# Kernel optimization log

Hardware: AMD Instinct MI355X
Metric: run time of the kernel (lower is better)

Reference implementation:

```python
"""One inference step of a hybrid decoder trunk (RetNet retention || HGRN2 gated linear recurrence, gated merge, SwiGLU FFN).

Each layer:  h = RMSNorm(x);  one combined input projection h @ w_in whose columns are partitioned into
  retention q,k (RET_HEADS x RET_DK), v and swish gate (RET_HEADS x RET_DV),
  HGRN2 query, forget logits (HG_HEADS x HG_DK), input and output gate (HG_HEADS x HG_DV),
  two per-channel merge-gate logits (D_MODEL each).
  Retention (rotary q/k, per-head decay gamma_h = 1 - 2^(-5-h), chunkwise recurrent form) -> per-head RMSNorm -> swish gate -> w_ret_out (to D_MODEL).
  HGRN2 (f = lb + (1-lb) sigmoid(z), S_t = diag(f_t) S_{t-1} + (1-f_t) i_t^T, o_t = S_t^T q_t, chunkwise form) -> per-head RMSNorm -> swish gate -> w_hgrn_out (to D_MODEL).
  merged = sigmoid(g_a) * y_ret + sigmoid(g_b) * y_hgrn;  x = x + merged @ w_out
  x = x + SwiGLU(RMSNorm(x));  final RMSNorm after the trunk.

Inputs:
  x_prompt   (BATCH, SEQ, D_MODEL)          new sequences, positions 0..SEQ-1
  x_sample   (DEC_BATCH, DEC_SEQ, D_MODEL)  new tokens at positions PAST_LEN..PAST_LEN+DEC_SEQ-1
  state_ret  (DEPTH, DEC_BATCH, RET_HEADS, RET_DK, RET_DV)  retention state after PAST_LEN tokens
  state_hgrn (DEPTH, DEC_BATCH, HG_HEADS, HG_DK, HG_DV)     HGRN2 state after PAST_LEN tokens
  weights stacked along a leading DEPTH axis.
Outputs (tuple):
  y_prompt          (BATCH, SEQ, D_MODEL)
  y_sample          (DEC_BATCH, DEC_SEQ, D_MODEL)
  state_ret_prompt  (DEPTH, BATCH, RET_HEADS, RET_DK, RET_DV)
  state_hgrn_prompt (DEPTH, BATCH, HG_HEADS, HG_DK, HG_DV)
  state_ret_sample  (DEPTH, DEC_BATCH, RET_HEADS, RET_DK, RET_DV)
  state_hgrn_sample (DEPTH, DEC_BATCH, HG_HEADS, HG_DK, HG_DV)
"""
import math
import jax, jax.numpy as jnp
from jax import lax
import numpy as np

D_MODEL = 2048
BATCH = 4
SEQ = 2048
DEPTH = 1
DEC_BATCH = 128
DEC_SEQ = 1
PAST_LEN = 16384

RET_HEADS = 8
RET_DK = 128
RET_DV = 256
RET_QK = RET_HEADS * RET_DK
RET_V = RET_HEADS * RET_DV
RET_CHUNK = 128
ROPE_BASE = 10000.0
HG_HEADS = 8
HG_DK = 128
HG_DV = 128
HG_K = HG_HEADS * HG_DK
HG_V = HG_HEADS * HG_DV
HG_CHUNK = 16
D_FF = -(-8 * D_MODEL // (3 * 256)) * 256
EPS = 1e-6

IN_SIZES = [RET_QK, RET_QK, RET_V, RET_V, HG_K, HG_K, HG_V, HG_V, D_MODEL, D_MODEL]
IN_TOTAL = int(sum(IN_SIZES))
IN_OFFSETS = [int(o) for o in np.cumsum(IN_SIZES)[:-1]]


def rms_norm(x, g):
    xf = x.astype(jnp.float32)
    y = xf * lax.rsqrt(jnp.mean(xf * xf, axis=-1, keepdims=True) + EPS)
    return (y * g.astype(jnp.float32)).astype(x.dtype)


def head_rms(o):
    return o * lax.rsqrt(jnp.mean(o * o, axis=-1, keepdims=True) + EPS)


def to_heads(a, n_heads):
    B, T, _ = a.shape
    return a.reshape(B, T, n_heads, -1).transpose(0, 2, 1, 3).astype(jnp.float32)


def from_heads(a):
    B, H, T, d = a.shape
    return a.transpose(0, 2, 1, 3).reshape(B, T, H * d)


def rotary(x, pos):
    half = x.shape[-1] // 2
    inv_freq = ROPE_BASE ** (-jnp.arange(half, dtype=jnp.float32) / half)
    ang = pos.astype(jnp.float32)[:, None] * inv_freq[None, :]
    cos, sin = jnp.cos(ang), jnp.sin(ang)
    x1, x2 = x[..., :half], x[..., half:]
    return jnp.concatenate([x1 * cos - x2 * sin, x2 * cos + x1 * sin], axis=-1)


def split_chunks(a, n_chunks, c):
    B, H, T, d = a.shape
    return a.reshape(B, H, n_chunks, c, d).transpose(2, 0, 1, 3, 4)


def merge_chunks(a):
    N, B, H, C, d = a.shape
    return a.transpose(1, 2, 0, 3, 4).reshape(B, H, N * C, d)


def retention_chunkwise(q, k, v, s0, log_gamma):
    '''o_n = sum_{m<=n} gamma^(n-m) (q_n . k_m) v_m + carried state; q,k (B,H,T,dk), v (B,H,T,dv), s0 (B,H,dk,dv).'''
    B, H, T, _ = q.shape
    C = math.gcd(T, RET_CHUNK)
    N = T // C
    idx = jnp.arange(C, dtype=jnp.float32)
    diff = idx[:, None] - idx[None, :]
    lg = log_gamma[:, None, None]
    decay_mask = jnp.where(diff >= 0, jnp.exp(jnp.maximum(diff, 0.0) * lg), 0.0)
    q_decay = jnp.exp((idx + 1.0)[None, :] * log_gamma[:, None])[..., None]
    k_decay = jnp.exp((C - 1.0 - idx)[None, :] * log_gamma[:, None])[..., None]
    chunk_decay = jnp.exp(C * log_gamma)[:, None, None]

    def step(S, blk):
        qc, kc, vc = blk
        scores = jnp.einsum('bhnd,bhmd->bhnm', qc, kc) * decay_mask
        o = (jnp.einsum('bhnm,bhme->bhne', scores, vc)
             + jnp.einsum('bhnd,bhde->bhne', qc * q_decay, S))
        S = chunk_decay * S + jnp.einsum('bhmd,bhme->bhde', kc * k_decay, vc)
        return S, o

    S, o = lax.scan(step, s0, (split_chunks(q, N, C), split_chunks(k, N, C), split_chunks(v, N, C)))
    return merge_chunks(o), S


def hgrn2_chunkwise(q, k, logf, v, s0):
    '''S_t = diag(f_t) S_{t-1} + k_t^T v_t, o_t = S_t^T q_t; q,k,logf (B,H,T,dk), v (B,H,T,dv), s0 (B,H,dk,dv).'''
    B, H, T, _ = q.shape
    C = math.gcd(T, HG_CHUNK)
    N = T // C
    pos = jnp.arange(C)
    causal = (pos[:, None] >= pos[None, :])[:, :, None]

    def step(S, blk):
        qc, kc, lfc, vc = blk
        b = jnp.cumsum(lfc, axis=-2)
        rel = jnp.where(causal, b[:, :, :, None, :] - b[:, :, None, :, :], -jnp.inf)
        A = jnp.einsum('bhnd,bhmd,bhnmd->bhnm', qc, kc, jnp.exp(rel))
        o = (jnp.einsum('bhnm,bhme->bhne', A, vc)
             + jnp.einsum('bhnd,bhde->bhne', qc * jnp.exp(b), S))
        b_last = b[:, :, -1:, :]
        S = (jnp.exp(b_last[:, :, 0, :])[..., None] * S
             + jnp.einsum('bhmd,bhme->bhde', kc * jnp.exp(b_last - b), vc))
        return S, o

    blocks = (split_chunks(q, N, C), split_chunks(k, N, C), split_chunks(logf, N, C), split_chunks(v, N, C))
    S, o = lax.scan(step, s0, blocks)
    return merge_chunks(o), S


def decoder_layer(x, pos, s_ret, s_hg, lb, w_in, w_ret_out, w_hgrn_out, w_out,
                  norm_mix, norm_ffn, hgrn_norm, w_ffn_in, w_ffn_out):
    h = rms_norm(x, norm_mix)
    proj = h @ w_in
    rq, rk, rv, rg, hq, hf, hi, hg, ga, gb = jnp.split(proj, IN_OFFSETS, axis=-1)

    log_gamma = jnp.log(1.0 - 2.0 ** (-5.0 - jnp.arange(RET_HEADS, dtype=jnp.float32)))
    q = rotary(to_heads(rq, RET_HEADS), pos)
    k = rotary(to_heads(rk, RET_HEADS), pos) * (RET_DK ** -0.5)
    v = to_heads(rv, RET_HEADS)
    o_r, s_ret_new = retention_chunkwise(q, k, v, s_ret.astype(jnp.float32), log_gamma)
    o_r = from_heads(head_rms(o_r)) * jax.nn.silu(rg.astype(jnp.float32))
    y_a = o_r.astype(x.dtype) @ w_ret_out

    lbh = lb.reshape(HG_HEADS, 1, HG_DK)
    z = to_heads(hf, HG_HEADS)
    logf = jnp.logaddexp(jnp.log(lbh), jnp.log1p(-lbh) + jax.nn.log_sigmoid(z))
    k_in = (1.0 - lbh) * jax.nn.sigmoid(-z)
    qh = jax.nn.silu(to_heads(hq, HG_HEADS))
    o_h, s_hg_new = hgrn2_chunkwise(qh, k_in, logf, to_heads(hi, HG_HEADS), s_hg.astype(jnp.float32))
    o_h = head_rms(o_h) * hgrn_norm.astype(jnp.float32)
    o_h = from_heads(o_h) * jax.nn.silu(hg.astype(jnp.float32))
    y_b = o_h.astype(x.dtype) @ w_hgrn_out

    merged = jax.nn.sigmoid(ga) * y_a + jax.nn.sigmoid(gb) * y_b
    x = x + merged @ w_out

    h2 = rms_norm(x, norm_ffn)
    g, u = jnp.split(h2 @ w_ffn_in, [D_FF], axis=-1)
    x = x + (jax.nn.silu(g) * u) @ w_ffn_out
    return x, s_ret_new, s_hg_new


def setup_inputs(seed: int = 0) -> dict:
    key = jax.random.key(seed)
    ks = jax.random.split(key, 16)
    f32 = jnp.float32
    nrm = lambda k, shape, s: (jax.random.normal(k, shape, f32) * s)
    return {
        'x_prompt': nrm(ks[0], (BATCH, SEQ, D_MODEL), 1.0),
        'x_sample': nrm(ks[1], (DEC_BATCH, DEC_SEQ, D_MODEL), 1.0),
        'state_ret': nrm(ks[2], (DEPTH, DEC_BATCH, RET_HEADS, RET_DK, RET_DV), 0.5),
        'state_hgrn': nrm(ks[3], (DEPTH, DEC_BATCH, HG_HEADS, HG_DK, HG_DV), 0.5),
        'w_in': nrm(ks[4], (DEPTH, D_MODEL, IN_TOTAL), D_MODEL ** -0.5),
        'w_ret_out': nrm(ks[5], (DEPTH, RET_V, D_MODEL), RET_V ** -0.5),
        'w_hgrn_out': nrm(ks[6], (DEPTH, HG_V, D_MODEL), HG_V ** -0.5),
        'w_out': nrm(ks[7], (DEPTH, D_MODEL, D_MODEL), D_MODEL ** -0.5),
        'norm_mix': 1.0 + nrm(ks[8], (DEPTH, D_MODEL), 0.02),
        'norm_ffn': 1.0 + nrm(ks[9], (DEPTH, D_MODEL), 0.02),
        'hgrn_norm': 1.0 + nrm(ks[10], (DEPTH, HG_DV), 0.02),
        'hgrn_lb_logits': nrm(ks[11], (DEPTH + 1, HG_K), 0.5),
        'w_ffn_in': nrm(ks[12], (DEPTH, D_MODEL, 2 * D_FF), D_MODEL ** -0.5),
        'w_ffn_out': nrm(ks[13], (DEPTH, D_FF, D_MODEL), D_FF ** -0.5),
        'norm_final': 1.0 + nrm(ks[14], (D_MODEL,), 0.02),
    }


def reference(x_prompt, x_sample, state_ret, state_hgrn, w_in, w_ret_out, w_hgrn_out, w_out,
              norm_mix, norm_ffn, hgrn_norm, hgrn_lb_logits, w_ffn_in, w_ffn_out, norm_final):
    lower_bounds = jnp.cumsum(jax.nn.softmax(hgrn_lb_logits.astype(jnp.float32), axis=0), axis=0)

    pos_prompt = jnp.arange(x_prompt.shape[1])
    pos_sample = PAST_LEN + jnp.arange(x_sample.shape[1])
    b_prompt = x_prompt.shape[0]

    xp, xs = x_prompt, x_sample
    ret_p, hg_p, ret_s, hg_s = [], [], [], []
    for l in range(DEPTH):
        lw = (w_in[l], w_ret_out[l], w_hgrn_out[l], w_out[l], norm_mix[l], norm_ffn[l],
              hgrn_norm[l], w_ffn_in[l], w_ffn_out[l])
        zr = jnp.zeros((b_prompt, RET_HEADS, RET_DK, RET_DV), jnp.float32)
        zh = jnp.zeros((b_prompt, HG_HEADS, HG_DK, HG_DV), jnp.float32)
        xp, sr, sh = decoder_layer(xp, pos_prompt, zr, zh, lower_bounds[l], *lw)
        ret_p.append(sr.astype(state_ret.dtype))
        hg_p.append(sh.astype(state_hgrn.dtype))
        xs, sr, sh = decoder_layer(xs, pos_sample, state_ret[l], state_hgrn[l], lower_bounds[l], *lw)
        ret_s.append(sr.astype(state_ret.dtype))
        hg_s.append(sh.astype(state_hgrn.dtype))

    y_prompt = rms_norm(xp, norm_final)
    y_sample = rms_norm(xs, norm_final)
    return (y_prompt, y_sample, jnp.stack(ret_p), jnp.stack(hg_p), jnp.stack(ret_s), jnp.stack(hg_s))
```

## Files before the change

kernel.hip:

```cpp
#include <hip/hip_runtime.h>
#include <cstdio>
#include <cstdint>
constexpr int DMODEL = 2048, MROWS = 8320, MPAD = 8448, NIN = 14336, DFF = 5632, NWAVES = 8;
constexpr float EPS = 1e-6f;
constexpr size_t MiB = 1u << 20;
constexpr size_t WS_CTL = 0, CTL_ZERO_BYTES = 1 * MiB;
constexpr size_t WS_WRO = 1 * MiB, WS_WHO = 9 * MiB, WS_WOUT = 13 * MiB, WS_WFI = 21 * MiB, WS_WFO = 65 * MiB, WS_WIN = 87 * MiB;
constexpr size_t WS_XB = 143 * MiB;
constexpr size_t WS_Q = 176 * MiB, WS_K = WS_Q + 8448ull * 1024 * 2, WS_V = 209 * MiB, WS_RG = 242 * MiB, WS_HQ = 275 * MiB, WS_LOGF = WS_HQ + 8448ull * 1024 * 2;
constexpr size_t WS_HI = WS_LOGF + 8448ull * 1024 * 4, WS_HG = WS_HI + 8448ull * 1024 * 2, WS_GA = WS_HG + 8448ull * 1024 * 2, WS_GB = WS_GA + 8448ull * 2048 * 2;
constexpr size_t WS_KVLOC = WS_GB + 8448ull * 2048 * 2;
constexpr size_t WS_HSLOC = WS_KVLOC + 64 * MiB;
constexpr size_t WS_OH = WS_HSLOC + 32 * MiB;
constexpr size_t WS_MISC = WS_OH + 8448ull * 1024 * 2;
constexpr size_t WS_RR1 = WS_MISC, WS_COS = WS_RR1 + 64 * 1024, WS_SIN = WS_COS + 2049 * 64 * 4 + 256, WS_LB = WS_SIN + 2049 * 64 * 4 + 256, WS_BTOT = WS_LB + 4096, WS_END = WS_BTOT + 512 * 128 * 4;
constexpr size_t WS_OR = WS_XB;
constexpr size_t WS_SRT = WS_WIN, WS_SHT = WS_WIN + 32 * MiB;
constexpr size_t WS_YT = WS_KVLOC;
constexpr size_t WS_MG = WS_Q;
constexpr size_t WS_X1B = WS_V;
constexpr size_t WS_ACT = WS_RG;
static_assert(WS_GB + 8448ull * 2048 * 2 == WS_KVLOC && WS_K + 8448ull * 1024 * 2 == WS_V && WS_V + 8448ull * 2048 * 2 == WS_RG && WS_RG + 8448ull * 2048 * 2 == WS_HQ, "map");
static_assert(WS_YT + 8448ull * 2048 * 4 <= WS_OH && WS_ACT + 8448ull * 5632 * 2 <= WS_GA && WS_END <= 541 * MiB, "map2");
constexpr int CW_BAR = 4096;
constexpr int CW_SS1 = 16384, CW_SS2 = 16384 + 8448;
static_assert((CW_SS2 + 8448) * 4 <= (int)CTL_ZERO_BYTES, "ctl");
constexpr int RING_BYTES = 131072, LDSCTL_OFF = RING_BYTES, MISC_OFF = LDSCTL_OFF + 320, LDS_BYTES = 147456;

#define GAS __attribute__((address_space(1)))
#define LAS __attribute__((address_space(3)))
typedef unsigned short bf16;
typedef unsigned v4u __attribute__((ext_vector_type(4)));
typedef unsigned v2u __attribute__((ext_vector_type(2)));
typedef float f32x4 __attribute__((ext_vector_type(4)));
typedef short bf16x8 __attribute__((ext_vector_type(8)));
typedef GAS unsigned gu32;
#define RLX_AGENT __ATOMIC_RELAXED, __HIP_MEMORY_SCOPE_AGENT
#define LDS_WAIT() asm volatile("s_waitcnt lgkmcnt(0)" ::: "memory")
#define VM_WAIT() asm volatile("s_waitcnt vmcnt(0)" ::: "memory")
__device__ __forceinline__ unsigned f2bf(float f) { unsigned u = __builtin_bit_cast(unsigned, f); return (u + 0x7fffu + ((u >> 16) & 1u)) >> 16; }
__device__ __forceinline__ unsigned pk2(float lo, float hi) { return f2bf(lo) | (f2bf(hi) << 16); }
__device__ __forceinline__ float bf2f(unsigned short b) { return __uint_as_float(((unsigned)b) << 16); }
namespace pg8 {
#define PG8_LAS __attribute__((address_space(3)))
typedef unsigned short bf16_t;
typedef short bf16x8 __attribute__((ext_vector_type(8)));
typedef float f32x4 __attribute__((ext_vector_type(4)));
typedef unsigned u32x4 __attribute__((ext_vector_type(4)));
constexpr int BM = 256, BK = 64, HALF = 128, HTB = HALF * BK * 2  , STAGE_BYTES = 8 * HTB, NXCD = 8, WGM = 8;

__host__ __device__ __forceinline__ int lds_byte(int r, int c) { const int st = (r >> 4) * 2 + (c >> 5), rr = r & 15, cc = c & 31, ob = rr * 64 + cc * 2; return st * 1024 + (ob ^ (((ob >> 9) & 1) << 5)); }
__host__ __device__ __forceinline__ void stage_rc(int b, int& R, int& C) { const int st = b / 1024, sb = b % 1024, swz = sb ^ (((sb >> 9) & 1) << 5); R = (st >> 1) * 16 + swz / 64; C = (st & 1) * 32 + (swz % 64) / 2; }
__host__ __device__ __forceinline__ int perm32(int rho) { const int n = rho >> 4, i = rho & 15; return 8 * (i >> 2) + 4 * n + (i & 3); }

struct Unit { int pm, pn; };
struct Gemm { const bf16_t* A; const bf16_t* Bt; int M, N, K; };

struct StaticOrder {
    int nM, nN, nwg, G, c;
    __host__ __device__ void init(int M, int N, int G_, int c_) { nM = M / BM; nN = N / BM; nwg = nM * nN; G = G_; c = c_; }
    __host__ __device__ bool next(int i, Unit& u) const {
        const long L = (long)i * G + c; if (L >= nwg) return false;
        int wgid = (int)L; { const int q = nwg / NXCD, r = nwg % NXCD, xcd = wgid % NXCD, off = wgid / NXCD; wgid = (xcd < r ? xcd * (q + 1) : r * (q + 1) + (xcd - r) * q) + off; }
        const int nig = WGM * nN, gid = wgid / nig, fm = gid * WGM, gsz = (nM - fm) < WGM ? (nM - fm) : WGM;
        u.pm = fm + ((wgid % nig) % gsz); u.pn = (wgid % nig) / gsz; return true;
    }
    __device__ __forceinline__ void a_ready(const Unit&) const {}
    __device__ __forceinline__ void done(const Unit&) const {}
};

__device__ __forceinline__ unsigned cvt_pk_bf16(float lo, float hi) { unsigned r; asm volatile("v_cvt_pk_bf16_f32 %0, %1, %2" : "=v"(r) : "v"(lo), "v"(hi)); return r; }
typedef float f32x2 __attribute__((ext_vector_type(2)));
typedef unsigned u32x2 __attribute__((ext_vector_type(2)));
__device__ __forceinline__ float sigm(float x) { return 1.0f / (1.0f + __expf(-x)); }
__device__ __forceinline__ f32x4 silu4(f32x4 v) { f32x4 o; o[0] = v[0] * sigm(v[0]); o[1] = v[1] * sigm(v[1]); o[2] = v[2] * sigm(v[2]); o[3] = v[3] * sigm(v[3]); return o; }
__device__ __forceinline__ f32x4 sigm4(f32x4 v) { f32x4 o; o[0] = sigm(v[0]); o[1] = sigm(v[1]); o[2] = sigm(v[2]); o[3] = sigm(v[3]); return o; }
__device__ __forceinline__ u32x4 pack8(f32x4 v0, f32x4 v1) { u32x4 w; w.x = cvt_pk_bf16(v0[0], v0[1]); w.y = cvt_pk_bf16(v0[2], v0[3]); w.z = cvt_pk_bf16(v1[0], v1[1]); w.w = cvt_pk_bf16(v1[2], v1[3]); return w; }
__device__ __forceinline__ u32x2 pack4(f32x4 v) { u32x2 w; w.x = cvt_pk_bf16(v[0], v[1]); w.y = cvt_pk_bf16(v[2], v[3]); return w; }
__device__ __forceinline__ f32x4 unpack4(u32x2 w) { f32x4 o; o[0] = __uint_as_float(w.x << 16); o[1] = __uint_as_float(w.x & 0xffff0000u); o[2] = __uint_as_float(w.y << 16); o[3] = __uint_as_float(w.y & 0xffff0000u); return o; }

struct EpiInProj {
    static constexpr bool PERM = true, AFTER_DRAIN = false;
    unsigned char* ws;
    __device__ __forceinline__ void operator()(const f32x4 (&acc)[2][2][4][2], const Unit& u, int wr, int wc, int fr, int fq) const {
        const int pn = u.pn, row0 = u.pm * BM + wr * 64 + fr;
        if (pn >= 28 && pn < 32) {
            float* Z = (float*)(ws + WS_LOGF); const int cs = (pn - 28) * 256 + wc * 32 + 8 * fq;
#pragma unroll
            for (int ai = 0; ai < 2; ++ai)
#pragma unroll
                for (int m = 0; m < 4; ++m) { const int r = row0 + ai * HALF + m * 16;
#pragma unroll
                    for (int bj = 0; bj < 2; ++bj)
#pragma unroll
                        for (int n = 0; n < 2; ++n) *(f32x4*)(Z + (size_t)r * 1024 + cs + bj * HALF + 4 * n) = acc[ai][bj][m][n]; }
        } else {
            size_t od; int pitch, p0, act; float sc = 1.0f;
            if (pn < 4) { od = WS_Q; pitch = 1024; p0 = 0; act = 0; } else if (pn < 8) { od = WS_K; pitch = 1024; p0 = 4; act = 0; sc = 0.08838834764831845f; }
            else if (pn < 16) { od = WS_V; pitch = 2048; p0 = 8; act = 0; } else if (pn < 24) { od = WS_RG; pitch = 2048; p0 = 16; act = 1; } else if (pn < 28) { od = WS_HQ; pitch = 1024; p0 = 24; act = 1; }
            else if (pn < 36) { od = WS_HI; pitch = 1024; p0 = 32; act = 0; } else if (pn < 40) { od = WS_HG; pitch = 1024; p0 = 36; act = 1; } else if (pn < 48) { od = WS_GA; pitch = 2048; p0 = 40; act = 2; } else { od = WS_GB; pitch = 2048; p0 = 48; act = 2; }
            bf16_t* dst = (bf16_t*)(ws + od);
            const int cs = (pn - p0) * 256 + wc * 32 + 8 * fq;
#pragma unroll
            for (int ai = 0; ai < 2; ++ai)
#pragma unroll
                for (int m = 0; m < 4; ++m) { const int r = row0 + ai * HALF + m * 16; bf16_t* rowp = dst + (size_t)r * pitch + cs;
#pragma unroll
                    for (int bj = 0; bj < 2; ++bj) { f32x4 v0 = acc[ai][bj][m][0] * sc, v1 = acc[ai][bj][m][1] * sc;
                        if (act == 1) { v0 = silu4(v0); v1 = silu4(v1); } else if (act == 2) { v0 = sigm4(v0); v1 = sigm4(v1); }
                        *(u32x4*)(rowp + bj * HALF) = pack8(v0, v1); } }
        }
    }
};
template <int SECOND> struct EpiGate {
    static constexpr bool PERM = true, AFTER_DRAIN = false;
    const bf16_t* G; float* YT; bf16_t* MG;
    __device__ __forceinline__ void operator()(const f32x4 (&acc)[2][2][4][2], const Unit& u, int wr, int wc, int fr, int fq) const {
        const int row0 = u.pm * BM + wr * 64 + fr, col0 = u.pn * BM + wc * 32 + 8 * fq;
#pragma unroll
        for (int ai = 0; ai < 2; ++ai)
#pragma unroll
            for (int m = 0; m < 4; ++m) { const size_t off = (size_t)(row0 + ai * HALF + m * 16) * 2048 + col0;
#pragma unroll
                for (int bj = 0; bj < 2; ++bj) { const u32x4 gw = *(const u32x4*)(G + off + bj * HALF);
                    f32x4 v0 = acc[ai][bj][m][0] * unpack4((u32x2){gw.x, gw.y}), v1 = acc[ai][bj][m][1] * unpack4((u32x2){gw.z, gw.w});
                    float* yp = YT + off + bj * HALF;
                    if (SECOND) { v0 += *(const f32x4*)yp; v1 += *(const f32x4*)(yp + 4); *(u32x4*)(MG + off + bj * HALF) = pack8(v0, v1); }
                    else { *(f32x4*)yp = v0; *(f32x4*)(yp + 4) = v1; } } }
        __builtin_amdgcn_s_waitcnt(0x0F70);
    }
};
struct EpiResid {
    static constexpr bool PERM = true, AFTER_DRAIN = false;
    const float* XP; const float* XS; float* OUT; bf16_t* XB; float* SS;
    __device__ __forceinline__ void operator()(const f32x4 (&acc)[2][2][4][2], const Unit& u, int wr, int wc, int fr, int fq) const {
        const int row0 = u.pm * BM + wr * 64 + fr, col0 = u.pn * BM + wc * 32 + 8 * fq;
#pragma unroll
        for (int ai = 0; ai < 2; ++ai)
#pragma unroll
            for (int m = 0; m < 4; ++m) { const int r = row0 + ai * HALF + m * 16; const bool live = r < 8320;
                const float* xi = (r < 8192 ? XP + (size_t)r * 2048 : XS + (size_t)(r - 8192) * 2048) + col0; float ss = 0.f;
#pragma unroll
                for (int bj = 0; bj < 2; ++bj) { f32x4 v0 = acc[ai][bj][m][0], v1 = acc[ai][bj][m][1];
                    if (live) { v0 += *(const f32x4*)(xi + bj * HALF); v1 += *(const f32x4*)(xi + bj * HALF + 4);
                        float* op = OUT + (size_t)r * 2048 + col0 + bj * HALF; *(f32x4*)op = v0; *(f32x4*)(op + 4) = v1; }
                    if (XB) *(u32x4*)(XB + (size_t)r * 2048 + col0 + bj * HALF) = pack8(v0, v1);
                    ss += (v0[0] * v0[0] + v0[1] * v0[1]) + (v0[2] * v0[2] + v0[3] * v0[3]) + (v1[0] * v1[0] + v1[1] * v1[1]) + (v1[2] * v1[2] + v1[3] * v1[3]); }
                ss += __shfl_xor(ss, 16); ss += __shfl_xor(ss, 32);
                if (fq == 0) atomicAdd(SS + r, ss); }
        __builtin_amdgcn_s_waitcnt(0x0F70);
    }
};
struct EpiSwiglu {
    static constexpr bool PERM = true, AFTER_DRAIN = false;
    const float* SS; bf16_t* ACT;
    __device__ __forceinline__ void operator()(const f32x4 (&acc)[2][2][4][2], const Unit& u, int wr, int wc, int fr, int fq) const {
        const int row0 = u.pm * BM + wr * 64 + fr, col0 = u.pn * HALF + wc * 32 + 8 * fq;
        float ssv[2][4];
#pragma unroll
        for (int ai = 0; ai < 2; ++ai)
#pragma unroll
            for (int m = 0; m < 4; ++m) ssv[ai][m] = SS[row0 + ai * HALF + m * 16];
        __builtin_amdgcn_s_waitcnt(0x0F70);
#pragma unroll
        for (int ai = 0; ai < 2; ++ai)
#pragma unroll
            for (int m = 0; m < 4; ++m) { const int r = row0 + ai * HALF + m * 16; const float r2 = 1.0f / sqrtf(ssv[ai][m] * (1.0f / 2048.0f) + 1e-6f);
                const f32x4 g0 = acc[ai][0][m][0] * r2, g1 = acc[ai][0][m][1] * r2, u0 = acc[ai][1][m][0] * r2, u1 = acc[ai][1][m][1] * r2;
                *(u32x4*)(ACT + (size_t)r * 5632 + col0) = pack8(silu4(g0) * u0, silu4(g1) * u1); }
    }
};
template <class Epi, class Sched, bool ALIGN_EPI = false, bool SP2 = false>
__device__ __forceinline__ void gemm_phase(PG8_LAS unsigned char* lds, const Gemm g, const Sched& S, const Epi& E) {
    const int tid = threadIdx.x, wid = __builtin_amdgcn_readfirstlane(tid >> 6), lane = tid & 63, wr = wid >> 2, wc = wid & 3, fr = lane & 15, fq = lane >> 4;
    const int K = g.K, nt = K / BK;
    unsigned voffA[2], voffB[2];
#pragma unroll
    for (int i = 0; i < 2; ++i) { int R, C; stage_rc(tid * 16 + i * 8192, R, C); const int Rb = Epi::PERM ? ((R & ~31) + perm32(R & 31)) : R;
        voffA[i] = (unsigned)(R * K + C) * 2u; voffB[i] = (unsigned)(Rb * K + C) * 2u; }
    const size_t kstep = (size_t)(BK * 2);
    const size_t hstep = (size_t)HALF * K * 2;
    const size_t tstep = 2 * hstep;
    const unsigned ldsw = (unsigned)wid * 1024u;
    const int aoff = lds_byte(wr * 64 + fr, fq * 8), boff = lds_byte(wc * 32 + fr, fq * 8);
#define PG8_SA(b, h) (((b) * 2 + (h)) * HTB)
#define PG8_SB(b, h) ((4 + (b) * 2 + (h)) * HTB)
#define PG8_STAGE(bufoff, gbase, voff) do { _Pragma("unroll") for (int _i = 0; _i < 2; ++_i) \
        __builtin_amdgcn_global_load_lds((const unsigned*)((const char*)(gbase) + (voff)[_i]), (PG8_LAS unsigned*)(lds + (bufoff) + ldsw + _i * 8192), 16, 0, 0); } while (0)
#define PG8_LDA(dst, b, h) do { _Pragma("unroll") for (int m = 0; m < 4; ++m) _Pragma("unroll") for (int k = 0; k < 2; ++k) dst[m][k] = *(const PG8_LAS bf16x8*)(lds + PG8_SA(b, h) + aoff + m * 2048 + k * 1024); } while (0)
#define PG8_LDB(dst, b, h) do { _Pragma("unroll") for (int n = 0; n < 2; ++n) _Pragma("unroll") for (int k = 0; k < 2; ++k) dst[n][k] = *(const PG8_LAS bf16x8*)(lds + PG8_SB(b, h) + boff + n * 2048 + k * 1024); } while (0)
#define PG8_MMA(ai, bj, At, Bt) do { __builtin_amdgcn_s_setprio(1); _Pragma("unroll") for (int m = 0; m < 4; ++m) _Pragma("unroll") for (int n = 0; n < 2; ++n) _Pragma("unroll") for (int k = 0; k < 2; ++k) \
        acc[ai][bj][m][n] = __builtin_amdgcn_mfma_f32_16x16x32_bf16(Bt[n][k], At[m][k], acc[ai][bj][m][n], 0, 0, 0); __builtin_amdgcn_s_setprio(0); } while (0)
#define PG8_WAIT_V(n) asm volatile("s_waitcnt vmcnt(" #n ")" ::: "memory")
#define PG8_WAIT_L(n) asm volatile("s_waitcnt lgkmcnt(" #n ")" ::: "memory")
#define PG8_BAR __builtin_amdgcn_s_barrier()
#define PG8_SCHED __builtin_amdgcn_sched_barrier(0)
    Unit cur, nxt; int ui = 0;
    if (!S.next(0, cur)) return;
    f32x4 acc[2][2][4][2];
#pragma unroll
    for (int a = 0; a < 2; ++a)
#pragma unroll
        for (int b = 0; b < 2; ++b)
#pragma unroll
            for (int m = 0; m < 4; ++m)
#pragma unroll
                for (int n = 0; n < 2; ++n) acc[a][b][m][n] = (f32x4){0.f, 0.f, 0.f, 0.f};
    bf16x8 At[4][2], B0[2][2], B1[2][2];
    const char* cA = (const char*)g.A + (size_t)cur.pm * tstep; const char* cB = (const char*)g.Bt + (size_t)cur.pn * tstep;
    S.a_ready(cur);
    if constexpr (SP2) {
        PG8_STAGE(PG8_SB(0, 0), cB, voffB); PG8_STAGE(PG8_SB(0, 1), cB + hstep, voffB); PG8_STAGE(PG8_SA(0, 0), cA, voffA); PG8_STAGE(PG8_SA(0, 1), cA + hstep, voffA);
        if (wr == 1) PG8_BAR;
        PG8_WAIT_V(2); PG8_BAR;
        PG8_STAGE(PG8_SB(1, 0), cB + kstep, voffB); PG8_STAGE(PG8_SA(1, 0), cA + kstep, voffA); PG8_STAGE(PG8_SB(1, 1), cB + hstep + kstep, voffB);
        PG8_WAIT_V(6); PG8_BAR;
    } else {
        PG8_STAGE(PG8_SB(0, 0), cB, voffB); PG8_STAGE(PG8_SA(0, 0), cA, voffA); PG8_STAGE(PG8_SB(0, 1), cB + hstep, voffB); PG8_STAGE(PG8_SA(0, 1), cA + hstep, voffA);
        if (wr == 1) PG8_BAR;
        PG8_WAIT_V(4); PG8_BAR;
        PG8_STAGE(PG8_SB(1, 0), cB + kstep, voffB); PG8_STAGE(PG8_SA(1, 0), cA + kstep, voffA); PG8_STAGE(PG8_SB(1, 1), cB + hstep + kstep, voffB);
        PG8_WAIT_V(6); PG8_BAR;
    }
    for (;;) {
        const bool has_next = S.next(ui + 1, nxt);
        const char* nA = has_next ? (const char*)g.A + (size_t)nxt.pm * tstep : cA; const char* nB = has_next ? (const char*)g.Bt + (size_t)nxt.pn * tstep : cB;
        for (int t = 0; t < nt; t += 2) {
            const bool last = (t == nt - 2);
            const char* a1 = cA + (size_t)(t + 1) * kstep;
            const char* a2 = last ? nA : cA + (size_t)(t + 2) * kstep; const char* b2 = last ? nB : cB + (size_t)(t + 2) * kstep;
            const char* a3 = a2 + kstep; const char* b3 = b2 + kstep;
            if (last && has_next) S.a_ready(nxt);
            if constexpr (SP2) {
            PG8_LDB(B0, 0, 0); PG8_LDB(B1, 0, 1); PG8_SCHED; PG8_LDA(At, 0, 0); PG8_STAGE(PG8_SA(1, 1), a1 + hstep, voffA);
            PG8_WAIT_V(8); PG8_WAIT_L(0); PG8_BAR; PG8_MMA(0, 0, At, B0); PG8_MMA(0, 1, At, B1); PG8_BAR; PG8_SCHED;
            PG8_LDA(At, 0, 1); PG8_STAGE(PG8_SB(0, 0), b2, voffB); PG8_STAGE(PG8_SB(0, 1), b2 + hstep, voffB); PG8_STAGE(PG8_SA(0, 0), a2, voffA);
            PG8_WAIT_V(8); PG8_WAIT_L(0); PG8_BAR; PG8_MMA(1, 0, At, B0); PG8_MMA(1, 1, At, B1); PG8_BAR; PG8_SCHED;
            PG8_LDB(B0, 1, 0); PG8_LDB(B1, 1, 1); PG8_SCHED; PG8_LDA(At, 1, 0); PG8_STAGE(PG8_SA(0, 1), a2 + hstep, voffA);
            PG8_WAIT_V(8); PG8_WAIT_L(0); PG8_BAR; PG8_MMA(0, 0, At, B0); PG8_MMA(0, 1, At, B1); PG8_BAR; PG8_SCHED;
            PG8_LDA(At, 1, 1); PG8_STAGE(PG8_SB(1, 0), b3, voffB); PG8_STAGE(PG8_SB(1, 1), b3 + hstep, voffB); PG8_STAGE(PG8_SA(1, 0), a3, voffA);
            PG8_WAIT_V(8); PG8_WAIT_L(0); PG8_BAR; PG8_MMA(1, 0, At, B0); PG8_MMA(1, 1, At, B1); PG8_BAR; PG8_SCHED;
            } else {
            PG8_LDB(B0, 0, 0); PG8_SCHED; PG8_LDA(At, 0, 0); PG8_STAGE(PG8_SA(1, 1), a1 + hstep, voffA);
            PG8_WAIT_L(8); PG8_BAR; PG8_WAIT_L(0); PG8_MMA(0, 0, At, B0); PG8_BAR; PG8_SCHED;
            PG8_LDB(B1, 0, 1); PG8_STAGE(PG8_SB(0, 0), b2, voffB);
            PG8_BAR; PG8_WAIT_L(0); PG8_MMA(0, 1, At, B1); PG8_BAR;
            PG8_LDA(At, 0, 1); PG8_STAGE(PG8_SA(0, 0), a2, voffA);
            PG8_BAR; PG8_WAIT_L(0); PG8_MMA(1, 0, At, B0); PG8_BAR; PG8_SCHED;
            PG8_STAGE(PG8_SB(0, 1), b2 + hstep, voffB);
            PG8_WAIT_V(6); PG8_BAR; PG8_MMA(1, 1, At, B1); PG8_BAR;
            PG8_LDB(B0, 1, 0); PG8_SCHED; PG8_LDA(At, 1, 0); PG8_STAGE(PG8_SA(0, 1), a2 + hstep, voffA);
            PG8_WAIT_L(8); PG8_BAR; PG8_WAIT_L(0); PG8_MMA(0, 0, At, B0); PG8_BAR; PG8_SCHED;
            PG8_LDB(B1, 1, 1); PG8_STAGE(PG8_SB(1, 0), b3, voffB);
            PG8_BAR; PG8_WAIT_L(0); PG8_MMA(0, 1, At, B1); PG8_BAR;
            PG8_LDA(At, 1, 1); PG8_STAGE(PG8_SA(1, 0), a3, voffA);
            PG8_BAR; PG8_WAIT_L(0); PG8_MMA(1, 0, At, B0); PG8_BAR; PG8_SCHED;
            PG8_STAGE(PG8_SB(1, 1), b3 + hstep, voffB);
            PG8_WAIT_V(6); PG8_BAR; PG8_MMA(1, 1, At, B1); PG8_BAR;
            }
        }
        if constexpr (ALIGN_EPI) { if (wr == 0) PG8_BAR; }
        if constexpr (!Epi::AFTER_DRAIN) { E(acc, cur, wr, wc, fr, fq); S.done(cur); }
        if (!has_next) break;
#pragma unroll
        for (int a = 0; a < 2; ++a)
#pragma unroll
            for (int b = 0; b < 2; ++b)
#pragma unroll
                for (int m = 0; m < 4; ++m)
#pragma unroll
                    for (int n = 0; n < 2; ++n) acc[a][b][m][n] = (f32x4){0.f, 0.f, 0.f, 0.f};
        cur = nxt; cA = nA; cB = nB; ++ui;
        if constexpr (ALIGN_EPI) { if (wr == 1) PG8_BAR; }
    }
    PG8_WAIT_V(0);
    if constexpr (!ALIGN_EPI) { if (wr == 0) PG8_BAR; }
    PG8_BAR;
    if constexpr (Epi::AFTER_DRAIN) { E.fused(acc, cur, wr, wc, fr, fq, lds, wid, lane); S.done(cur); }
#undef PG8_SA
#undef PG8_SB
#undef PG8_STAGE
#undef PG8_LDA
#undef PG8_LDB
#undef PG8_MMA
#undef PG8_WAIT_V
#undef PG8_WAIT_L
#undef PG8_BAR
#undef PG8_SCHED
}
}
#define XB_TMO      128
#define XB_XCNT(j)  (256  + 64 * (j))
#define XB_XSUB(j)  (1280 + 64 * (j))
#define XB_XGEN(j)  (2304 + 64 * (j))
#define XB_TOP      3328
#define XB_TOPGEN   3392
#define XCD_BAR_WORDS 3456
#define XB_SPIN_CAP (1u << 18)

__device__ __forceinline__ unsigned xb_ld(unsigned* p)              { return __hip_atomic_load(p, __ATOMIC_RELAXED, __HIP_MEMORY_SCOPE_AGENT); }
__device__ __forceinline__ unsigned xb_add(unsigned* p, unsigned v) { return __hip_atomic_fetch_add(p, v, __ATOMIC_RELAXED, __HIP_MEMORY_SCOPE_AGENT); }
__device__ __forceinline__ unsigned xb_xcc_id() { return (unsigned)__builtin_amdgcn_s_getreg((3 << 11) | 20) & 0xFu; }
#define XB_SPIN(cond, bar) do { unsigned _sp = 0; while (cond) { __builtin_amdgcn_s_sleep(1); \
    if ((++_sp & 255u) == 0u) { if (xb_ld(&(bar)[XB_TMO])) break; if (_sp > XB_SPIN_CAP) { atomicAdd(&(bar)[XB_TMO], 1u); break; } } } } while (0)

struct XcdBarrier {
    unsigned* bar; unsigned x;
    volatile LAS unsigned* st;
};

__device__ __forceinline__ XcdBarrier xcd_barrier_post(unsigned* bar, volatile LAS unsigned* st) {
    XcdBarrier b; b.bar = bar; b.x = xb_xcc_id(); b.st = st;
    if (threadIdx.x == 0) (void)xb_add(&bar[XB_XCNT(b.x)], 1u);
    return b;
}
__device__ __forceinline__ void xcd_barrier_complete(unsigned* bar, unsigned x, unsigned& nloc, unsigned& nx) {
    const unsigned G = gridDim.x * gridDim.y * gridDim.z;
    unsigned sum, cnt, mine, sp = 0u;
    for (;;) {
        sum = 0u; cnt = 0u; mine = 0u;
#pragma unroll
        for (unsigned j = 0; j < 16; ++j) { const unsigned c = xb_ld(&bar[XB_XCNT(j)]); sum += c; cnt += (c > 0u) ? 1u : 0u; mine = (j == x) ? c : mine; }
        if (sum == G) break;
        __builtin_amdgcn_s_sleep(1);
        if ((++sp & 255u) == 0u) { if (xb_ld(&bar[XB_TMO])) break; if (sp > XB_SPIN_CAP) { atomicAdd(&bar[XB_TMO], 1u); break; } }
    }
    nloc = mine > 0u ? mine : 1u; nx = cnt > 0u ? cnt : 1u;
}

__device__ __forceinline__ void xcd_barrier(const XcdBarrier& b) {
    asm volatile("s_waitcnt vmcnt(0)" ::: "memory");
    __syncthreads();
    if (threadIdx.x == 0) {
        unsigned* bar = b.bar;
        __builtin_amdgcn_s_waitcnt(0);
        unsigned nloc = b.st[0], nx = b.st[1];
        if (nloc == 0u) { xcd_barrier_complete(bar, b.x, nloc, nx); b.st[0] = nloc; b.st[1] = nx; }
        const unsigned old = xb_add(&bar[XB_XSUB(b.x)], 1u);
        const unsigned gen = old / nloc;
        if (old + 1u == (gen + 1u) * nloc) {
            __builtin_amdgcn_fence(__ATOMIC_RELEASE, "agent");
            asm volatile("s_waitcnt vmcnt(0)" ::: "memory");
            const unsigned og = xb_add(&bar[XB_TOP], 1u);
            const unsigned tg = og / nx;
            if (og + 1u == (tg + 1u) * nx) xb_add(&bar[XB_TOPGEN], 1u);
            else XB_SPIN(xb_ld(&bar[XB_TOPGEN]) == tg, bar);
            __builtin_amdgcn_fence(__ATOMIC_ACQUIRE, "agent");
            xb_add(&bar[XB_XGEN(b.x)], 1u);
            asm volatile("s_waitcnt vmcnt(0)" ::: "memory");
        } else {
            XB_SPIN(xb_ld(&bar[XB_XGEN(b.x)]) == gen, bar);
            __builtin_amdgcn_fence(__ATOMIC_ACQUIRE, "agent");
            asm volatile("s_waitcnt vmcnt(0)" ::: "memory");
        }
    }
    __syncthreads();
}
struct Frame {
    LAS unsigned char* lds; volatile LAS unsigned* MISC; gu32* ctl;
    int tid, lane, wave, vcu, G;
    float* out; unsigned char* ws;
};
__device__ __forceinline__ float wave_sum(float v) {
#pragma unroll
    for (int o = 1; o < 64; o <<= 1) v += __shfl_xor(v, o);
    return v;
}
template <int MODE> __device__ __forceinline__ int rowmap(int n) {
    if (MODE == 1) { if (n >= 2048) return n; const int j = n & 127, hb = n & ~127; return hb + (j < 64 ? 8 * (j >> 2) + (j & 3) : 8 * ((j - 64) >> 2) + 4 + (j & 3)); }
    if (MODE == 2) { return n < DFF ? (n >> 7) * 256 + (n & 127) : ((n - DFF) >> 7) * 256 + 128 + ((n - DFF) & 127); }
    return n;
}
template <int MODE> __device__ __forceinline__ void p0_transpose_item(const float* W, int K, int N, bf16* WT, const float* g, LAS unsigned* T, int item, int lane) {
    const int nblk = N / 64, kb = item / nblk, nb = item % nblk, k0 = 64 * kb, n0 = 64 * nb;
    const int l15 = lane & 15, lg = lane >> 4;
    f32x4 v[16];
#pragma unroll
    for (int i = 0; i < 16; ++i) { const int row = 8 * (i >> 1) + 2 * lg + (i & 1); v[i] = *(const f32x4*)(W + (size_t)(k0 + row) * N + n0 + 4 * l15); }
    if (g) {
#pragma unroll
        for (int i = 0; i < 16; ++i) { const int row = 8 * (i >> 1) + 2 * lg + (i & 1); v[i] = v[i] * g[k0 + row]; } }
#pragma unroll
    for (int p = 0; p < 8; ++p)
#pragma unroll
        for (int j = 0; j < 4; ++j) T[(4 * l15 + j) * 33 + 4 * p + lg] = pk2(v[2 * p][j], v[2 * p + 1][j]);
    LDS_WAIT(); asm volatile("" ::: "memory");
    const int c = lane & 7;
#pragma unroll
    for (int i = 0; i < 8; ++i) { const int n = (lane >> 3) + 8 * i; const LAS unsigned* s = T + n * 33 + 4 * c;
        v4u o; o.x = s[0]; o.y = s[1]; o.z = s[2]; o.w = s[3];
        *(GAS v4u*)(WT + (size_t)rowmap<MODE>(n0 + n) * K + k0 + 8 * c) = o; }
    LDS_WAIT(); asm volatile("" ::: "memory");
}
struct Args { const float* in[15]; float* out; unsigned char* ws; int ph_lo, ph_hi, use_bar, pad; };
__device__ __forceinline__ void p0_prologue(Frame& F, const Args& A) {
    LAS unsigned* scr = (LAS unsigned*)(F.lds + F.wave * 16384);
    const int gw = F.vcu * NWAVES + F.wave, NGW = F.G * NWAVES;
    unsigned char* ws = F.ws;
    constexpr int I_IN = 32 * (NIN / 64), I_RO = 32 * 32, I_HO = 16 * 32, I_OUT = 32 * 32, I_FI = 32 * (2 * DFF / 64), I_FO = (DFF / 64) * 32;
    constexpr int NITEMS = I_IN + I_RO + I_HO + I_OUT + I_FI + I_FO;
    for (int it = gw; it < NITEMS; it += NGW) {
        int r = it;
        if (r < I_IN) { p0_transpose_item<0>(A.in[4], 2048, NIN, (bf16*)(ws + WS_WIN), A.in[8], scr, r, F.lane); continue; } r -= I_IN;
        if (r < I_RO) { p0_transpose_item<0>(A.in[5], 2048, 2048, (bf16*)(ws + WS_WRO), nullptr, scr, r, F.lane); continue; } r -= I_RO;
        if (r < I_HO) { p0_transpose_item<0>(A.in[6], 1024, 2048, (bf16*)(ws + WS_WHO), nullptr, scr, r, F.lane); continue; } r -= I_HO;
        if (r < I_OUT) { p0_transpose_item<0>(A.in[7], 2048, 2048, (bf16*)(ws + WS_WOUT), nullptr, scr, r, F.lane); continue; } r -= I_OUT;
        if (r < I_FI) { p0_transpose_item<2>(A.in[12], 2048, 2 * DFF, (bf16*)(ws + WS_WFI), A.in[9], scr, r, F.lane); continue; } r -= I_FI;
        p0_transpose_item<0>(A.in[13], DFF, 2048, (bf16*)(ws + WS_WFO), nullptr, scr, r, F.lane);
    }
    bf16* XB = (bf16*)(ws + WS_XB);
    for (int m = gw; m < MPAD; m += NGW) {
        GAS unsigned long long* o8 = (GAS unsigned long long*)(XB + (size_t)m * 2048) + F.lane;
        if (m < MROWS) {
            const float* xrow = m < 8192 ? A.in[0] + (size_t)m * 2048 : A.in[1] + (size_t)(m - 8192) * 2048;
            const GAS f32x4* xr = (const GAS f32x4*)xrow + F.lane;
            f32x4 v[8]; float s = 0.f;
#pragma unroll
            for (int j = 0; j < 8; ++j) { v[j] = xr[64 * j]; s += (v[j].x * v[j].x + v[j].y * v[j].y) + (v[j].z * v[j].z + v[j].w * v[j].w); }
            const float rr = 1.0f / sqrtf(wave_sum(s) * (1.0f / 2048.0f) + EPS);
#pragma unroll
            for (int j = 0; j < 8; ++j) o8[64 * j] = (unsigned long long)pk2(v[j].x * rr, v[j].y * rr) | ((unsigned long long)pk2(v[j].z * rr, v[j].w * rr) << 32);
        } else {
#pragma unroll
            for (int j = 0; j < 8; ++j) o8[64 * j] = 0ull;
        }
    }
    { float* COS = (float*)(ws + WS_COS); float* SIN = (float*)(ws + WS_SIN);
      for (int i = (F.vcu * NWAVES + F.wave) * 64 + F.lane; i < 2049 * 64; i += F.G * NWAVES * 64) { const int p = i >> 6, j = i & 63; const int pos = p < 2048 ? p : 16384;
          const float inv = powf(10000.0f, -(float)j / 64.0f); const float ang = (float)pos * inv; float sn, cs; sincosf(ang, &sn, &cs); COS[i] = cs; SIN[i] = sn; } }
    { float* LB = (float*)(ws + WS_LB); const int i = (F.vcu * NWAVES + F.wave) * 64 + F.lane; if (i < 1024) { const float l0 = A.in[11][i], l1 = A.in[11][1024 + i]; LB[i] = 1.0f / (1.0f + expf(l1 - l0)); } }
}
typedef short bf16x4v __attribute__((ext_vector_type(4)));
#define MFMA16(a, b, c) __builtin_amdgcn_mfma_f32_16x16x32_bf16((a), (b), (c), 0, 0, 0)
constexpr int TP = 136;
constexpr size_t OUT_YS = 8192ull * 2048, OUT_SRP = 8320ull * 2048, OUT_SHP = OUT_SRP + 4ull * 8 * 128 * 256, OUT_SRS = OUT_SHP + 4ull * 8 * 128 * 128, OUT_SHS = OUT_SRS + 128ull * 8 * 128 * 256;
__device__ __forceinline__ float lg2gamma(int h) { return log2f(1.0f - exp2f(-5.0f - (float)h)); }
__device__ __forceinline__ float bfe(const v4u& w, int j) { const unsigned x = w[j >> 1]; return __uint_as_float((j & 1) ? (x & 0xffff0000u) : (x << 16)); }
__device__ __forceinline__ bf16x8 pack_f8(const float* v) { v4u w; w.x = pk2(v[0], v[1]); w.y = pk2(v[2], v[3]); w.z = pk2(v[4], v[5]); w.w = pk2(v[6], v[7]); return __builtin_bit_cast(bf16x8, w); }

__device__ __forceinline__ void p2_ret_item(Frame& F, int item) {
    unsigned char* ws = F.ws;
    const int c = item & 15, h = (item >> 4) & 7, b = item >> 7, r0 = b * 2048 + c * 128;
    const int w = F.wave, l15 = F.lane & 15, g = F.lane >> 4;
    LAS bf16* KT = (LAS bf16*)F.lds; LAS bf16* VT = KT + 128 * TP;
    const bf16* Kg = (const bf16*)(ws + WS_K); const bf16* Vg = (const bf16*)(ws + WS_V);
    const float* COS = (const float*)(ws + WS_COS); const float* SIN = (const float*)(ws + WS_SIN);
    const float lg = lg2gamma(h);
    __syncthreads();
#pragma unroll
    for (int i = 0; i < 2; ++i) { const int u = F.tid + 512 * i, m = u & 127, d0 = (u >> 7) * 8;
        const bf16* kp = Kg + (size_t)(r0 + m) * 1024 + h * 128 + d0; const v4u a = *(const v4u*)kp, bb = *(const v4u*)(kp + 64);
        const int pos = c * 128 + m; const f32x4 c0 = *(const f32x4*)(COS + pos * 64 + d0), c1 = *(const f32x4*)(COS + pos * 64 + d0 + 4), s0 = *(const f32x4*)(SIN + pos * 64 + d0), s1 = *(const f32x4*)(SIN + pos * 64 + d0 + 4);
        const float dec = exp2f((float)(127 - m) * lg);
#pragma unroll
        for (int j = 0; j < 8; ++j) { const float x1 = bfe(a, j), x2 = bfe(bb, j), cj = j < 4 ? c0[j & 3] : c1[j & 3], sj = j < 4 ? s0[j & 3] : s1[j & 3];
            KT[(d0 + j) * TP + m] = (bf16)f2bf((x1 * cj - x2 * sj) * dec); KT[(64 + d0 + j) * TP + m] = (bf16)f2bf((x2 * cj + x1 * sj) * dec); } }
#pragma unroll
    for (int i = 0; i < 8; ++i) { const int u = F.tid + 512 * i, m = u & 127, e0 = (u >> 7) * 8;
        const v4u a = *(const v4u*)(Vg + (size_t)(r0 + m) * 2048 + h * 256 + e0);
#pragma unroll
        for (int j = 0; j < 8; ++j) VT[(e0 + j) * TP + m] = (bf16)((a[j >> 1] >> (16 * (j & 1))) & 0xffffu); }
    __syncthreads();
    f32x4 acc[8][2];
#pragma unroll
    for (int dt = 0; dt < 8; ++dt) { acc[dt][0] = (f32x4){0.f, 0.f, 0.f, 0.f}; acc[dt][1] = (f32x4){0.f, 0.f, 0.f, 0.f}; }
#pragma unroll
    for (int ks = 0; ks < 4; ++ks) {
        const bf16x8 b0 = *(const LAS bf16x8*)&VT[(32 * w + l15) * TP + 32 * ks + 8 * g], b1 = *(const LAS bf16x8*)&VT[(32 * w + 16 + l15) * TP + 32 * ks + 8 * g];
#pragma unroll
        for (int dt = 0; dt < 8; ++dt) { const bf16x8 af = *(const LAS bf16x8*)&KT[(16 * dt + l15) * TP + 32 * ks + 8 * g];
            acc[dt][0] = MFMA16(af, b0, acc[dt][0]); acc[dt][1] = MFMA16(af, b1, acc[dt][1]); } }
    float* out = (float*)(ws + WS_KVLOC) + (size_t)item * 256 * 128;
#pragma unroll
    for (int dt = 0; dt < 8; ++dt)
#pragma unroll
        for (int et = 0; et < 2; ++et) *(f32x4*)(out + (32 * w + 16 * et + l15) * 128 + 16 * dt + 4 * g) = acc[dt][et];
}
__device__ __forceinline__ void p2_hg_item(Frame& F, int item) {
    unsigned char* ws = F.ws;
    const int sc = item & 15, h = (item >> 4) & 7, b = item >> 7, r0 = b * 2048 + sc * 128;
    const int w = F.wave, l15 = F.lane & 15, g = F.lane >> 4;
    LAS bf16* KT = (LAS bf16*)F.lds; LAS bf16* VT = KT + 128 * TP; LAS float* LQ = (LAS float*)(VT + 128 * TP);
    const float* Z = (const float*)(ws + WS_LOGF); const bf16* HI = (const bf16*)(ws + WS_HI); const float* LB = (const float*)(ws + WS_LB);
    __syncthreads();
    const int d = F.tid & 127, q = F.tid >> 7; const float oml = 1.0f - LB[h * 128 + d];
    float lf[32], kin[32]; float L = 0.f;
#pragma unroll
    for (int i = 0; i < 32; ++i) { const float z = Z[(size_t)(r0 + 32 * q + i) * 1024 + h * 128 + d]; kin[i] = oml / (1.0f + __expf(z)); lf[i] = log1pf(-kin[i]); L += lf[i]; }
    LQ[q * 128 + d] = L;
#pragma unroll
    for (int i = 0; i < 4; ++i) { const int u = F.tid + 512 * i, m = u & 127, e0 = (u >> 7) * 8;
        const v4u a = *(const v4u*)(HI + (size_t)(r0 + m) * 1024 + h * 128 + e0);
#pragma unroll
        for (int j = 0; j < 8; ++j) VT[(e0 + j) * TP + m] = (bf16)((a[j >> 1] >> (16 * (j & 1))) & 0xffffu); }
    __syncthreads();
    float run = 0.f;
#pragma unroll
    for (int q2 = 1; q2 < 4; ++q2) if (q2 > q) run += LQ[q2 * 128 + d];
#pragma unroll
    for (int blk = 3; blk >= 0; --blk) { float v[8];
#pragma unroll
        for (int jj = 7; jj >= 0; --jj) { const int i = 8 * blk + jj; v[jj] = kin[i] * __expf(run); run += lf[i]; }
        *(LAS bf16x8*)&KT[d * TP + 32 * q + 8 * blk] = pack_f8(v); }
    if (q == 0) ((float*)(ws + WS_BTOT))[item * 128 + d] = run;
    __syncthreads();
    f32x4 acc[8];
#pragma unroll
    for (int dt = 0; dt < 8; ++dt) acc[dt] = (f32x4){0.f, 0.f, 0.f, 0.f};
#pragma unroll
    for (int ks = 0; ks < 4; ++ks) { const bf16x8 b0 = *(const LAS bf16x8*)&VT[(16 * w + l15) * TP + 32 * ks + 8 * g];
#pragma unroll
        for (int dt = 0; dt < 8; ++dt) { const bf16x8 af = *(const LAS bf16x8*)&KT[(16 * dt + l15) * TP + 32 * ks + 8 * g]; acc[dt] = MFMA16(af, b0, acc[dt]); } }
    float* out = (float*)(ws + WS_HSLOC) + (size_t)item * 128 * 128;
#pragma unroll
    for (int dt = 0; dt < 8; ++dt) *(f32x4*)(out + (16 * w + l15) * 128 + 16 * dt + 4 * g) = acc[dt];
}
__device__ __forceinline__ void p2_sret_all(Frame& F, const Args& A) {
    unsigned char* ws = F.ws;
    LAS float* qs = (LAS float*)F.lds; LAS float* ks = qs + 128; LAS float* vs = ks + 128; LAS float* ored = vs + 256;
    const bf16* Q = (const bf16*)(ws + WS_Q); const bf16* K = (const bf16*)(ws + WS_K); const bf16* V = (const bf16*)(ws + WS_V);
    const int e4 = F.tid & 63, dq = F.tid >> 6;
    int it = F.vcu; if (it >= 1024) return;
    f32x4 s[16];
    { const float* Sin = A.in[2] + (size_t)it * 128 * 256;
#pragma unroll
      for (int i = 0; i < 16; ++i) s[i] = *(const f32x4*)(Sin + (size_t)(16 * dq + i) * 256 + 4 * e4); }
    for (; it < 1024; it += F.G) {
        const int h = it & 7, b = it >> 3, r = 8192 + b;
        __syncthreads();
        if (F.tid < 64) { const int d = F.tid; const float cs = ((const float*)(ws + WS_COS))[2048 * 64 + d], sn = ((const float*)(ws + WS_SIN))[2048 * 64 + d];
            const float q1 = bf2f(Q[(size_t)r * 1024 + h * 128 + d]), q2 = bf2f(Q[(size_t)r * 1024 + h * 128 + 64 + d]), k1 = bf2f(K[(size_t)r * 1024 + h * 128 + d]), k2 = bf2f(K[(size_t)r * 1024 + h * 128 + 64 + d]);
            qs[d] = q1 * cs - q2 * sn; qs[d + 64] = q2 * cs + q1 * sn; ks[d] = k1 * cs - k2 * sn; ks[d + 64] = k2 * cs + k1 * sn; }
        else if (F.tid >= 256) { const int e = F.tid - 256; vs[e] = bf2f(V[(size_t)r * 2048 + h * 256 + e]); }
        __syncthreads();
        const float gam = 1.0f - exp2f(-5.0f - (float)h);
        float* Sout = F.out + OUT_SRS + (size_t)it * 128 * 256;
        const f32x4 v4 = *(const LAS f32x4*)&vs[4 * e4]; f32x4 o = (f32x4){0.f, 0.f, 0.f, 0.f};
#pragma unroll
        for (int i = 0; i < 16; ++i) { const int d = 16 * dq + i; s[i] = s[i] * gam + v4 * ks[d]; *(f32x4*)(Sout + (size_t)d * 256 + 4 * e4) = s[i]; o += s[i] * qs[d]; }
        *(LAS f32x4*)&ored[dq * 256 + 4 * e4] = o;
        if (it + F.G < 1024) { const float* Sin = A.in[2] + (size_t)(it + F.G) * 128 * 256;
#pragma unroll
            for (int i = 0; i < 16; ++i) s[i] = *(const f32x4*)(Sin + (size_t)(16 * dq + i) * 256 + 4 * e4); }
        __syncthreads();
        if (F.wave == 0) { float oo[4]; float ss = 0.f;
#pragma unroll
            for (int k = 0; k < 4; ++k) { const int e = F.lane + 64 * k; float t = 0.f;
#pragma unroll
                for (int j = 0; j < 8; ++j) t += ored[j * 256 + e];
                oo[k] = t; ss += t * t; }
            const float rr = 1.0f / sqrtf(wave_sum(ss) * (1.0f / 256.0f) + EPS);
            const bf16* RG = (const bf16*)(ws + WS_RG); bf16* OR = (bf16*)(ws + WS_OR);
#pragma unroll
            for (int k = 0; k < 4; ++k) { const size_t ix = (size_t)r * 2048 + h * 256 + F.lane + 64 * k; OR[ix] = (bf16)f2bf(oo[k] * rr * bf2f(RG[ix])); } }
    }
}
__device__ __forceinline__ void p2_shg_all(Frame& F, const Args& A) {
    unsigned char* ws = F.ws;
    LAS float* qs = (LAS float*)F.lds; LAS float* fs = qs + 128; LAS float* kn = fs + 128; LAS float* vs = kn + 128; LAS float* ored = vs + 128;
    const int e4 = F.tid & 31, dq = F.tid >> 5;
    int it = F.vcu; if (it >= 1024) return;
    f32x4 s[8];
    { const float* Sin = A.in[3] + (size_t)it * 128 * 128;
#pragma unroll
      for (int i = 0; i < 8; ++i) s[i] = *(const f32x4*)(Sin + (size_t)(8 * dq + i) * 128 + 4 * e4); }
    for (; it < 1024; it += F.G) {
        const int h = it & 7, b = it >> 3, r = 8192 + b;
        __syncthreads();
        if (F.tid < 128) { const int d = F.tid; const size_t ix = (size_t)r * 1024 + h * 128 + d; const float z = ((const float*)(ws + WS_LOGF))[ix]; const float lb = ((const float*)(ws + WS_LB))[h * 128 + d];
            const float kin = (1.0f - lb) / (1.0f + __expf(z)); kn[d] = kin; fs[d] = 1.0f - kin; qs[d] = bf2f(((const bf16*)(ws + WS_HQ))[ix]); vs[d] = bf2f(((const bf16*)(ws + WS_HI))[ix]); }
        __syncthreads();
        float* Sout = F.out + OUT_SHS + (size_t)it * 128 * 128;
        const f32x4 v4 = *(const LAS f32x4*)&vs[4 * e4]; f32x4 o = (f32x4){0.f, 0.f, 0.f, 0.f};
#pragma unroll
        for (int i = 0; i < 8; ++i) { const int d = 8 * dq + i; s[i] = s[i] * fs[d] + v4 * kn[d]; *(f32x4*)(Sout + (size_t)d * 128 + 4 * e4) = s[i]; o += s[i] * qs[d]; }
        *(LAS f32x4*)&ored[dq * 128 + 4 * e4] = o;
        if (it + F.G < 1024) { const float* Sin = A.in[3] + (size_t)(it + F.G) * 128 * 128;
#pragma unroll
            for (int i = 0; i < 8; ++i) s[i] = *(const f32x4*)(Sin + (size_t)(8 * dq + i) * 128 + 4 * e4); }
        __syncthreads();
        if (F.wave == 0) { float oo[2]; float ss = 0.f;
#pragma unroll
            for (int k = 0; k < 2; ++k) { const int e = F.lane + 64 * k; float t = 0.f;
#pragma unroll
                for (int j = 0; j < 16; ++j) t += ored[j * 128 + e];
                oo[k] = t; ss += t * t; }
            const float rr = 1.0f / sqrtf(wave_sum(ss) * (1.0f / 128.0f) + EPS);
            const bf16* HG = (const bf16*)(ws + WS_HG); bf16* OH = (bf16*)(ws + WS_OH);
#pragma unroll
            for (int k = 0; k < 2; ++k) { const int e = F.lane + 64 * k; const size_t ix = (size_t)r * 1024 + h * 128 + e; OH[ix] = (bf16)f2bf(oo[k] * rr * A.in[10][e] * bf2f(HG[ix])); } }
    }
}
__device__ __forceinline__ void p2_phase(Frame& F, const Args& A) {
#ifndef PROBE_SUB
#define PROBE_SUB -1
#endif
    for (int rep = 0; rep < (PROBE_SUB == 20 ? 2 : 1); ++rep) for (int it = F.vcu; it < 512; it += F.G) p2_ret_item(F, it);
    for (int rep = 0; rep < (PROBE_SUB == 21 ? 2 : 1); ++rep) for (int it = F.vcu; it < 512; it += F.G) p2_hg_item(F, it);
    for (int rep = 0; rep < (PROBE_SUB == 22 ? 2 : 1); ++rep) p2_sret_all(F, A);
    for (int rep = 0; rep < (PROBE_SUB == 23 ? 2 : 1); ++rep) p2_shg_all(F, A);
}
__device__ __forceinline__ void p3_phase(Frame& F) {
    unsigned char* ws = F.ws;
    LAS float* TR = (LAS float*)F.lds;
    const int el = F.tid >> 5, d4 = F.tid & 31;
    for (int u = F.vcu; u < 32 * 16 + 32 * 8; u += F.G) {
        const bool ret = u < 512; const int uu = ret ? u : u - 512; const int bh = ret ? uu >> 4 : uu >> 3, e = 16 * (ret ? uu & 15 : uu & 7) + el;
        f32x4 S = (f32x4){0.f, 0.f, 0.f, 0.f};
        if (ret) {
            const float cd = exp2f(128.0f * lg2gamma(bh & 7));
            const float* kv = (const float*)(ws + WS_KVLOC) + ((size_t)bh * 16 * 256 + e) * 128 + 4 * d4; bf16* st = (bf16*)(ws + WS_SRT) + ((size_t)bh * 16 * 256 + e) * 128 + 4 * d4;
            f32x4 x[16];
#pragma unroll
            for (int c = 0; c < 16; ++c) x[c] = *(const f32x4*)(kv + (size_t)c * 256 * 128);
#pragma unroll
            for (int c = 0; c < 16; ++c) { v2u p; p.x = pk2(S[0], S[1]); p.y = pk2(S[2], S[3]); *(v2u*)(st + (size_t)c * 256 * 128) = p; S = S * cd + x[c]; }
        } else {
            const float* hs = (const float*)(ws + WS_HSLOC) + ((size_t)bh * 16 * 128 + e) * 128 + 4 * d4; bf16* st = (bf16*)(ws + WS_SHT) + ((size_t)bh * 16 * 128 + e) * 128 + 4 * d4;
            const float* bt = (const float*)(ws + WS_BTOT) + (size_t)bh * 16 * 128 + 4 * d4;
            f32x4 x[16], bb[16];
#pragma unroll
            for (int c = 0; c < 16; ++c) { x[c] = *(const f32x4*)(hs + (size_t)c * 128 * 128); bb[c] = *(const f32x4*)(bt + c * 128); }
#pragma unroll
            for (int c = 0; c < 16; ++c) { v2u p; p.x = pk2(S[0], S[1]); p.y = pk2(S[2], S[3]); *(v2u*)(st + (size_t)c * 128 * 128) = p;
                S[0] = S[0] * __expf(bb[c][0]) + x[c][0]; S[1] = S[1] * __expf(bb[c][1]) + x[c][1]; S[2] = S[2] * __expf(bb[c][2]) + x[c][2]; S[3] = S[3] * __expf(bb[c][3]) + x[c][3]; }
        }
        __syncthreads();
#pragma unroll
        for (int i = 0; i < 4; ++i) TR[(4 * d4 + i) * 17 + el] = S[i];
        __syncthreads();
        { const int d = F.tid >> 2, q = F.tid & 3; const LAS float* t = TR + d * 17 + 4 * q; const f32x4 o = (f32x4){t[0], t[1], t[2], t[3]};
          const int e0 = 16 * (ret ? uu & 15 : uu & 7) + 4 * q;
          float* fo = ret ? F.out + OUT_SRP + ((size_t)bh * 128 + d) * 256 + e0 : F.out + OUT_SHP + ((size_t)bh * 128 + d) * 128 + e0;
          *(f32x4*)fo = o; }
    }
}
__device__ __forceinline__ void p4_ret_item(Frame& F, int item) {
    unsigned char* ws = F.ws;
    const int c = item & 15, h = (item >> 4) & 7, b = item >> 7, r0 = b * 2048 + c * 128;
    const int w = F.wave, l15 = F.lane & 15, g = F.lane >> 4;
    LAS bf16* KS = (LAS bf16*)F.lds; LAS bf16* VT = KS + 128 * TP;
    const bf16* Qg = (const bf16*)(ws + WS_Q); const bf16* Kg = (const bf16*)(ws + WS_K); const bf16* Vg = (const bf16*)(ws + WS_V);
    const float* COS = (const float*)(ws + WS_COS); const float* SIN = (const float*)(ws + WS_SIN);
    const float lg = lg2gamma(h);
    __syncthreads();
#pragma unroll
    for (int i = 0; i < 2; ++i) { const int u = F.tid + 512 * i, d0 = (u & 7) * 8, m = u >> 3;
        const bf16* kp = Kg + (size_t)(r0 + m) * 1024 + h * 128 + d0; const v4u a = *(const v4u*)kp, bb = *(const v4u*)(kp + 64);
        const int pos = c * 128 + m; const f32x4 c0 = *(const f32x4*)(COS + pos * 64 + d0), c1 = *(const f32x4*)(COS + pos * 64 + d0 + 4), s0 = *(const f32x4*)(SIN + pos * 64 + d0), s1 = *(const f32x4*)(SIN + pos * 64 + d0 + 4);
        float o1[8], o2[8];
#pragma unroll
        for (int j = 0; j < 8; ++j) { const float x1 = bfe(a, j), x2 = bfe(bb, j), cj = j < 4 ? c0[j & 3] : c1[j & 3], sj = j < 4 ? s0[j & 3] : s1[j & 3]; o1[j] = x1 * cj - x2 * sj; o2[j] = x2 * cj + x1 * sj; }
        *(LAS bf16x8*)&KS[m * TP + d0] = pack_f8(o1); *(LAS bf16x8*)&KS[m * TP + 64 + d0] = pack_f8(o2); }
#pragma unroll
    for (int i = 0; i < 8; ++i) { const int u = F.tid + 512 * i, m = u & 127, e0 = (u >> 7) * 8;
        const v4u a = *(const v4u*)(Vg + (size_t)(r0 + m) * 2048 + h * 256 + e0);
#pragma unroll
        for (int j = 0; j < 8; ++j) VT[(e0 + j) * TP + m] = (bf16)((a[j >> 1] >> (16 * (j & 1))) & 0xffffu); }
    bf16x8 qf[4];
    { const int n = 16 * w + l15, pos = c * 128 + n; const bf16* qp = Qg + (size_t)(r0 + n) * 1024 + h * 128 + 8 * g;
      const v4u a0 = *(const v4u*)qp, a1 = *(const v4u*)(qp + 32), a2 = *(const v4u*)(qp + 64), a3 = *(const v4u*)(qp + 96);
      float r0v[8], r1v[8], r2v[8], r3v[8];
#pragma unroll
      for (int hlf = 0; hlf < 2; ++hlf) { const int dd = 32 * hlf + 8 * g;
          const f32x4 c0 = *(const f32x4*)(COS + pos * 64 + dd), c1 = *(const f32x4*)(COS + pos * 64 + dd + 4), s0 = *(const f32x4*)(SIN + pos * 64 + dd), s1 = *(const f32x4*)(SIN + pos * 64 + dd + 4);
#pragma unroll
          for (int j = 0; j < 8; ++j) { const float cj = j < 4 ? c0[j & 3] : c1[j & 3], sj = j < 4 ? s0[j & 3] : s1[j & 3];
              const float x1 = hlf == 0 ? bfe(a0, j) : bfe(a1, j), x2 = hlf == 0 ? bfe(a2, j) : bfe(a3, j);
              if (hlf == 0) { r0v[j] = x1 * cj - x2 * sj; r2v[j] = x2 * cj + x1 * sj; } else { r1v[j] = x1 * cj - x2 * sj; r3v[j] = x2 * cj + x1 * sj; } } }
      qf[0] = pack_f8(r0v); qf[1] = pack_f8(r1v); qf[2] = pack_f8(r2v); qf[3] = pack_f8(r3v); }
    __syncthreads();
    f32x4 O[16];
    { const bf16* st = (const bf16*)(ws + WS_SRT) + (size_t)item * 256 * 128 + 8 * g;
#pragma unroll
      for (int et = 0; et < 16; ++et) { f32x4 t = (f32x4){0.f, 0.f, 0.f, 0.f};
#pragma unroll
          for (int ks = 0; ks < 4; ++ks) { const bf16x8 sf = *(const bf16x8*)(st + (size_t)(16 * et + l15) * 128 + 32 * ks); t = MFMA16(qf[ks], sf, t); }
          O[et] = t; }
      float rs[4];
#pragma unroll
      for (int reg = 0; reg < 4; ++reg) rs[reg] = exp2f((float)(16 * w + 4 * g + reg + 1) * lg);
#pragma unroll
      for (int et = 0; et < 16; ++et)
#pragma unroll
          for (int reg = 0; reg < 4; ++reg) O[et][reg] *= rs[reg]; }
    bf16x8 pf[4];
#pragma unroll
    for (int s = 0; s < 4; ++s) { float pv[8];
#pragma unroll
        for (int hf = 0; hf < 2; ++hf) { const int mt = 2 * s + hf; f32x4 dd = (f32x4){0.f, 0.f, 0.f, 0.f};
            if (mt <= w) {
#pragma unroll
                for (int ks = 0; ks < 4; ++ks) { const bf16x8 kf = *(const LAS bf16x8*)&KS[(16 * mt + l15) * TP + 32 * ks + 8 * g]; dd = MFMA16(kf, qf[ks], dd); }
#pragma unroll
                for (int reg = 0; reg < 4; ++reg) { const int m = 16 * mt + 4 * g + reg, n = 16 * w + l15; dd[reg] = n >= m ? dd[reg] * exp2f((float)(n - m) * lg) : 0.f; } }
#pragma unroll
            for (int reg = 0; reg < 4; ++reg) pv[4 * hf + reg] = dd[reg]; }
        pf[s] = pack_f8(pv); }
#pragma unroll
    for (int s = 0; s < 4; ++s) if (2 * s <= w) {
#pragma unroll
        for (int et = 0; et < 16; ++et) { const LAS bf16* vp = &VT[(16 * et + l15) * TP + 32 * s + 4 * g];
            const bf16x4v lo = *(const LAS bf16x4v*)vp, hi = *(const LAS bf16x4v*)(vp + 16);
            const bf16x8 vf = __builtin_shufflevector(lo, hi, 0, 1, 2, 3, 4, 5, 6, 7); O[et] = MFMA16(pf[s], vf, O[et]); } }
    float ss[4] = {0.f, 0.f, 0.f, 0.f};
#pragma unroll
    for (int et = 0; et < 16; ++et)
#pragma unroll
        for (int reg = 0; reg < 4; ++reg) ss[reg] += O[et][reg] * O[et][reg];
#pragma unroll
    for (int reg = 0; reg < 4; ++reg) { float v = ss[reg]; v += __shfl_xor(v, 1); v += __shfl_xor(v, 2); v += __shfl_xor(v, 4); v += __shfl_xor(v, 8); ss[reg] = 1.0f / sqrtf(v * (1.0f / 256.0f) + EPS); }
    const bf16* RG = (const bf16*)(ws + WS_RG); bf16* OR = (bf16*)(ws + WS_OR);
#pragma unroll
    for (int reg = 0; reg < 4; ++reg) { const size_t rb = (size_t)(r0 + 16 * w + 4 * g + reg) * 2048 + h * 256 + l15;
#pragma unroll
        for (int et = 0; et < 16; ++et) OR[rb + 16 * et] = (bf16)f2bf(O[et][reg] * ss[reg] * bf2f(RG[rb + 16 * et])); }
}
__device__ __forceinline__ void p4_hg_item(Frame& F, const Args& A, int item) {
    unsigned char* ws = F.ws;
    const int sc = item & 15, h = (item >> 4) & 7, b = item >> 7, r0 = b * 2048 + sc * 128;
    const int w = F.wave, l15 = F.lane & 15, g = F.lane >> 4;
    LAS bf16* QP = (LAS bf16*)F.lds;
    LAS bf16* KP = QP + 64 * TP;
    LAS bf16* KU = KP + 64 * TP;
    LAS bf16* VT = KU + 128 * 72;
    LAS float* E15 = (LAS float*)(VT + 128 * 72);
    LAS float* OB = E15 + 4 * 128;
    const float* Z = (const float*)(ws + WS_LOGF); const bf16* HQ = (const bf16*)(ws + WS_HQ); const bf16* HI = (const bf16*)(ws + WS_HI); const float* LB = (const float*)(ws + WS_LB);
    f32x4 S[8];
    { const bf16* st = (const bf16*)(ws + WS_SHT) + (size_t)item * 128 * 128 + (size_t)(16 * w + l15) * 128 + 4 * g;
#pragma unroll
      for (int dt = 0; dt < 8; ++dt) { const v2u p = *(const v2u*)(st + 16 * dt); S[dt][0] = __uint_as_float(p.x << 16); S[dt][1] = __uint_as_float(p.x & 0xffff0000u); S[dt][2] = __uint_as_float(p.y << 16); S[dt][3] = __uint_as_float(p.y & 0xffff0000u); } }
    for (int hf = 0; hf < 2; ++hf) {
        const int rh = r0 + 64 * hf;
        __syncthreads();
        { const int d = F.tid & 127, sq = F.tid >> 7; const float oml = 1.0f - LB[h * 128 + d];
          float kin[16], bcum[16]; float bb = 0.f;
#pragma unroll
          for (int t = 0; t < 16; ++t) { const size_t ix = (size_t)(rh + 16 * sq + t) * 1024 + h * 128 + d; const float z = Z[ix]; const float q = bf2f(HQ[ix]);
              kin[t] = oml / (1.0f + __expf(z)); bb += log1pf(-kin[t]); bcum[t] = bb;
              QP[(16 * sq + t) * TP + d] = (bf16)f2bf(q * __expf(bb)); KP[(16 * sq + t) * TP + d] = (bf16)f2bf(kin[t] * __expf(fminf(-bb, 80.0f))); }
          E15[sq * 128 + d] = __expf(bb);
          float v[8];
#pragma unroll
          for (int t = 0; t < 8; ++t) v[t] = kin[t] * __expf(bb - bcum[t]);
          *(LAS bf16x8*)&KU[d * 72 + 16 * sq] = pack_f8(v);
#pragma unroll
          for (int t = 0; t < 8; ++t) v[t] = kin[8 + t] * __expf(bb - bcum[8 + t]);
          *(LAS bf16x8*)&KU[d * 72 + 16 * sq + 8] = pack_f8(v); }
#pragma unroll
        for (int i = 0; i < 2; ++i) { const int u = F.tid + 512 * i, m = u & 63, e0 = (u >> 6) * 8;
            const v4u a = *(const v4u*)(HI + (size_t)(rh + m) * 1024 + h * 128 + e0);
#pragma unroll
            for (int j = 0; j < 8; ++j) VT[(e0 + j) * 72 + m] = (bf16)((a[j >> 1] >> (16 * (j & 1))) & 0xffffu); }
        __syncthreads();
        const bf16x8 zero8 = (bf16x8){0, 0, 0, 0, 0, 0, 0, 0};
#pragma unroll
        for (int sq = 0; sq < 4; ++sq) {
            f32x4 at = (f32x4){0.f, 0.f, 0.f, 0.f};
#pragma unroll
            for (int ks = 0; ks < 4; ++ks) { const bf16x8 kf = *(const LAS bf16x8*)&KP[(16 * sq + l15) * TP + 32 * ks + 8 * g], qf = *(const LAS bf16x8*)&QP[(16 * sq + l15) * TP + 32 * ks + 8 * g]; at = MFMA16(kf, qf, at); }
            float pv[8];
#pragma unroll
            for (int reg = 0; reg < 4; ++reg) { pv[reg] = (4 * g + reg) <= l15 ? at[reg] : 0.f; pv[4 + reg] = 0.f; }
            const bf16x8 pfr = pack_f8(pv);
            f32x4 o;
            { const bf16x4v lo = *(const LAS bf16x4v*)&VT[(16 * w + l15) * 72 + 16 * sq + 4 * g]; const bf16x8 vf = __builtin_shufflevector(lo, (bf16x4v){0, 0, 0, 0}, 0, 1, 2, 3, 4, 5, 6, 7);
              const f32x4 z4 = {0.f, 0.f, 0.f, 0.f}; o = MFMA16(pfr, vf, z4); }
#pragma unroll
            for (int ks = 0; ks < 4; ++ks) { float sv[8];
#pragma unroll
                for (int jj = 0; jj < 8; ++jj) sv[jj] = S[2 * ks + (jj >> 2)][jj & 3];
                const bf16x8 sf = pack_f8(sv);
                const LAS bf16* qp = &QP[(16 * sq + l15) * TP + 32 * ks + 4 * g]; const bf16x4v lo = *(const LAS bf16x4v*)qp, hi = *(const LAS bf16x4v*)(qp + 16);
                const bf16x8 qf = __builtin_shufflevector(lo, hi, 0, 1, 2, 3, 4, 5, 6, 7); o = MFMA16(qf, sf, o); }
#pragma unroll
            for (int reg = 0; reg < 4; ++reg) OB[(16 * sq + 4 * g + reg) * 132 + 16 * w + l15] = o[reg];
            const bf16x8 vu = g < 2 ? *(const LAS bf16x8*)&VT[(16 * w + l15) * 72 + 16 * sq + 8 * g] : zero8;
#pragma unroll
            for (int dt = 0; dt < 8; ++dt) { const f32x4 ed = *(const LAS f32x4*)&E15[sq * 128 + 16 * dt + 4 * g];
                const bf16x8 kf = g < 2 ? *(const LAS bf16x8*)&KU[(16 * dt + l15) * 72 + 16 * sq + 8 * g] : zero8;
                S[dt] = MFMA16(kf, vu, S[dt] * ed); }
        }
        __syncthreads();
        { const bf16* HG = (const bf16*)(ws + WS_HG); bf16* OH = (bf16*)(ws + WS_OH);
#pragma unroll
          for (int i = 0; i < 8; ++i) { const int t = 8 * w + i; const float v0 = OB[t * 132 + F.lane], v1 = OB[t * 132 + 64 + F.lane];
              const float rr = 1.0f / sqrtf(wave_sum(v0 * v0 + v1 * v1) * (1.0f / 128.0f) + EPS); const size_t ix = (size_t)(rh + t) * 1024 + h * 128 + F.lane;
              OH[ix] = (bf16)f2bf(v0 * rr * A.in[10][F.lane] * bf2f(HG[ix])); OH[ix + 64] = (bf16)f2bf(v1 * rr * A.in[10][64 + F.lane] * bf2f(HG[ix + 64])); } }
    }
}
__device__ __forceinline__ void p4_phase(Frame& F, const Args& A) {
    for (int rep = 0; rep < (PROBE_SUB == 40 ? 2 : 1); ++rep) for (int it = F.vcu; it < 512; it += F.G) p4_ret_item(F, it);
    for (int rep = 0; rep < (PROBE_SUB == 41 ? 2 : 1); ++rep) for (int it = F.vcu; it < 512; it += F.G) p4_hg_item(F, A, it);
}
namespace mini {
using pg8::bf16_t; using pg8::u32x2; using pg8::silu4; using pg8::sigm4; using pg8::pack4; using pg8::unpack4;
constexpr int AP = 136;
template <bool TWO> __device__ __forceinline__ void core(Frame& F, const bf16_t* A, int lda, int K, const bf16_t* bp0, const bf16_t* bp1, f32x4 (&acc0)[8], f32x4 (&acc1)[8]) {
    LAS bf16* AS = (LAS bf16*)F.lds; const int l15 = F.lane & 15, g = F.lane >> 4; const int nch = K >> 7; int cc = F.vcu % nch;
    v4u pre[4]; bf16x8 b0[4], b1[4];
    const int prow = F.tid >> 4, pc = (F.tid & 15) * 8;
#pragma unroll
    for (int i = 0; i < 4; ++i) pre[i] = *(const v4u*)(A + (size_t)(prow + 32 * i) * lda + cc * 128 + pc);
    if (bp0) {
#pragma unroll
        for (int u = 0; u < 4; ++u) { b0[u] = *(const bf16x8*)(bp0 + cc * 128 + 32 * u); if (TWO) b1[u] = *(const bf16x8*)(bp1 + cc * 128 + 32 * u); } }
    __syncthreads();
    for (int c = 0; c < nch; ++c) {
        LAS bf16* buf = AS + (c & 1) * (128 * AP);
#pragma unroll
        for (int i = 0; i < 4; ++i) *(LAS v4u*)&buf[(prow + 32 * i) * AP + pc] = pre[i];
        bf16x8 c0[4], c1[4];
#pragma unroll
        for (int u = 0; u < 4; ++u) { c0[u] = b0[u]; if (TWO) c1[u] = b1[u]; }
        cc = cc + 1 == nch ? 0 : cc + 1;
        if (c + 1 < nch) {
#pragma unroll
            for (int i = 0; i < 4; ++i) pre[i] = *(const v4u*)(A + (size_t)(prow + 32 * i) * lda + cc * 128 + pc);
            if (bp0) {
#pragma unroll
                for (int u = 0; u < 4; ++u) { b0[u] = *(const bf16x8*)(bp0 + cc * 128 + 32 * u); if (TWO) b1[u] = *(const bf16x8*)(bp1 + cc * 128 + 32 * u); } } }
        __syncthreads();
        if (bp0) {
#pragma unroll
            for (int u = 0; u < 4; ++u)
#pragma unroll
                for (int rt = 0; rt < 8; ++rt) { const bf16x8 a = *(const LAS bf16x8*)&buf[(16 * rt + l15) * AP + 32 * u + 8 * g];
                    acc0[rt] = __builtin_amdgcn_mfma_f32_16x16x32_bf16(c0[u], a, acc0[rt], 0, 0, 0); if (TWO) acc1[rt] = __builtin_amdgcn_mfma_f32_16x16x32_bf16(c1[u], a, acc1[rt], 0, 0, 0); } }
    }
}
#define MINI_ZERO(acc) _Pragma("unroll") for (int _i = 0; _i < 8; ++_i) acc[_i] = (f32x4){0.f, 0.f, 0.f, 0.f}
__device__ __forceinline__ void inproj(Frame& F) {
    unsigned char* ws = F.ws; const int l15 = F.lane & 15, g = F.lane >> 4;
    if (F.vcu >= NIN / 16) return;
    const int t = F.vcu + F.G * F.wave; const bool has = t < NIN / 16; const int n0 = 16 * t;
    f32x4 acc[8]; MINI_ZERO(acc);
    core<false>(F, (const bf16_t*)(ws + WS_XB) + 8192ull * 2048, 2048, 2048, has ? (const bf16_t*)(ws + WS_WIN) + (size_t)(n0 + l15) * 2048 + 8 * g : nullptr, nullptr, acc, acc);
    if (!has) return;
    const int c = n0 + 4 * g;
    if (c >= 7168 && c < 8192) {
#pragma unroll
        for (int rt = 0; rt < 8; ++rt) *(f32x4*)((float*)(ws + WS_LOGF) + (size_t)(8192 + 16 * rt + l15) * 1024 + (c - 7168)) = acc[rt];
        return; }
    size_t od; int pitch, c0, act; float sc = 1.0f;
    if (c < 1024) { od = WS_Q; pitch = 1024; c0 = 0; act = 0; } else if (c < 2048) { od = WS_K; pitch = 1024; c0 = 1024; act = 0; sc = 0.08838834764831845f; }
    else if (c < 4096) { od = WS_V; pitch = 2048; c0 = 2048; act = 0; } else if (c < 6144) { od = WS_RG; pitch = 2048; c0 = 4096; act = 1; } else if (c < 7168) { od = WS_HQ; pitch = 1024; c0 = 6144; act = 1; }
    else if (c < 9216) { od = WS_HI; pitch = 1024; c0 = 8192; act = 0; } else if (c < 10240) { od = WS_HG; pitch = 1024; c0 = 9216; act = 1; } else if (c < 12288) { od = WS_GA; pitch = 2048; c0 = 10240; act = 2; } else { od = WS_GB; pitch = 2048; c0 = 12288; act = 2; }
#pragma unroll
    for (int rt = 0; rt < 8; ++rt) { f32x4 v = acc[rt] * sc; if (act == 1) v = silu4(v); else if (act == 2) v = sigm4(v);
        *(u32x2*)((bf16_t*)(ws + od) + (size_t)(8192 + 16 * rt + l15) * pitch + (c - c0)) = pack4(v); }
}
__device__ __forceinline__ void outproj(Frame& F) {
    unsigned char* ws = F.ws; const int l15 = F.lane & 15, g = F.lane >> 4;
    if (F.vcu >= 128) return;
    const int t = F.vcu + F.G * F.wave; const bool has = t < 128; const int n0 = 16 * t;
    f32x4 ya[8], yb[8]; MINI_ZERO(ya); MINI_ZERO(yb);
    core<false>(F, (const bf16_t*)(ws + WS_OR) + 8192ull * 2048, 2048, 2048, has ? (const bf16_t*)(ws + WS_WRO) + (size_t)(n0 + l15) * 2048 + 8 * g : nullptr, nullptr, ya, ya);
    core<false>(F, (const bf16_t*)(ws + WS_OH) + 8192ull * 1024, 1024, 1024, has ? (const bf16_t*)(ws + WS_WHO) + (size_t)(n0 + l15) * 1024 + 8 * g : nullptr, nullptr, yb, yb);
    if (!has) return;
#pragma unroll
    for (int rt = 0; rt < 8; ++rt) { const size_t ix = (size_t)(8192 + 16 * rt + l15) * 2048 + n0 + 4 * g;
        const f32x4 ga = unpack4(*(const u32x2*)((const bf16_t*)(ws + WS_GA) + ix)), gb = unpack4(*(const u32x2*)((const bf16_t*)(ws + WS_GB) + ix));
        *(u32x2*)((bf16_t*)(ws + WS_MG) + ix) = pack4(ga * ya[rt] + gb * yb[rt]); }
}
__device__ __forceinline__ void resid(Frame& F, const bf16_t* Arows  , const bf16_t* Bt, int K, const float* XI  , float* XO  , bf16_t* XBo  , float* SS  ) {
    const int l15 = F.lane & 15, g = F.lane >> 4;
    if (F.vcu >= 128) return;
    const int t = F.vcu + F.G * F.wave; const bool has = t < 128; const int n0 = 16 * t;
    f32x4 acc[8]; MINI_ZERO(acc);
    core<false>(F, Arows, K, K, has ? Bt + (size_t)(n0 + l15) * K + 8 * g : nullptr, nullptr, acc, acc);
    if (!has) return;
#pragma unroll
    for (int rt = 0; rt < 8; ++rt) { const int rl = 16 * rt + l15; const size_t ix = (size_t)rl * 2048 + n0 + 4 * g;
        f32x4 v = acc[rt] + *(const f32x4*)(XI + ix); *(f32x4*)(XO + ix) = v;
        if (XBo) *(u32x2*)(XBo + ix) = pack4(v);
        float ss = (v[0] * v[0] + v[1] * v[1]) + (v[2] * v[2] + v[3] * v[3]); ss += __shfl_xor(ss, 16); ss += __shfl_xor(ss, 32);
        if (g == 0) atomicAdd(SS + rl, ss); }
}
__device__ __forceinline__ void swiglu(Frame& F) {
    unsigned char* ws = F.ws; const int l15 = F.lane & 15, g = F.lane >> 4;
    const int t = F.vcu + F.G * F.wave; const bool has = t < DFF / 16; const int ng = ((16 * t) >> 7) * 256 + ((16 * t) & 127);
    f32x4 ag[8], au[8]; MINI_ZERO(ag); MINI_ZERO(au);
    const bf16_t* A = (const bf16_t*)(ws + WS_X1B) + 8192ull * 2048;
    const bf16_t* bg = has ? (const bf16_t*)(ws + WS_WFI) + (size_t)(ng + l15) * 2048 + 8 * g : nullptr;
    core<true>(F, A, 2048, 2048, bg, has ? bg + 128 * 2048 : nullptr, ag, au);
    if (!has) return;
    const float* SS1 = (const float*)(F.ctl + CW_SS1);
#pragma unroll
    for (int rt = 0; rt < 8; ++rt) { const int r = 8192 + 16 * rt + l15; const float r2 = 1.0f / sqrtf(SS1[r] * (1.0f / 2048.0f) + EPS);
        *(u32x2*)((bf16_t*)(ws + WS_ACT) + (size_t)r * DFF + 16 * t + 4 * g) = pack4(silu4(ag[rt] * r2) * (au[rt] * r2)); }
}
}
__global__ void __launch_bounds__(NWAVES * 64, 2) mk_fwd(Args args) {
    extern __shared__ __attribute__((aligned(16))) unsigned char lds[];
    Frame F;
    F.lds = (LAS unsigned char*)lds; F.MISC = (volatile LAS unsigned*)(F.lds + MISC_OFF);
    F.tid = threadIdx.x; F.lane = F.tid & 63; F.wave = __builtin_amdgcn_readfirstlane(F.tid >> 6);
    F.G = gridDim.x; { const int bx = blockIdx.x; F.vcu = (F.G % 8 == 0) ? (bx % 8) * (F.G / 8) + bx / 8 : bx; }
    F.ws = args.ws; F.out = args.out; F.ctl = (gu32*)(args.ws + WS_CTL);
    for (int u = F.tid; u < (LDS_BYTES - LDSCTL_OFF) / 4; u += NWAVES * 64) ((LAS unsigned*)(F.lds + LDSCTL_OFF))[u] = 0u;
    __syncthreads();
    XcdBarrier bar; bar.bar = (unsigned*)(F.ctl + CW_BAR); bar.x = 0; bar.st = nullptr;
    if (args.use_bar) bar = xcd_barrier_post((unsigned*)(F.ctl + CW_BAR), F.MISC + 8);
    const int lo = args.ph_lo, hi = args.ph_hi;
#define IN(k) (lo <= (k) && (k) < hi)
#define SEAM(k) do { if (IN(k) && IN((k) + 1)) xcd_barrier(bar); } while (0)
#ifndef PROBE_REPEAT
#define PROBE_REPEAT -1
#endif
#define NREP(k) ((PROBE_REPEAT == (k)) ? 2 : 1)
    unsigned char* ws = args.ws;
    if (PROBE_REPEAT == 0) { p0_prologue(F, args); xcd_barrier(bar); }
    if (IN(0)) { p0_prologue(F, args); } SEAM(0);
#define P1_BODY { \
        pg8::Gemm g{(const pg8::bf16_t*)(ws + WS_XB), (const pg8::bf16_t*)(ws + WS_WIN), 8192, NIN, 2048}; pg8::StaticOrder S; S.init(8192, NIN, F.G, (int)blockIdx.x); \
        pg8::EpiInProj E{ws}; \
        pg8::gemm_phase<pg8::EpiInProj, pg8::StaticOrder, true, true>(F.lds, g, S, E); mini::inproj(F); }
    if (PROBE_REPEAT == 1) { P1_BODY xcd_barrier(bar); }
    if (IN(1)) P1_BODY SEAM(1);
    if (PROBE_REPEAT == 2) { p2_phase(F, args); xcd_barrier(bar); }
    if (IN(2)) { p2_phase(F, args); } SEAM(2);
    if (PROBE_REPEAT == 3) { p3_phase(F); xcd_barrier(bar); }
    if (IN(3)) { p3_phase(F); } SEAM(3);
    if (PROBE_REPEAT == 4) { p4_phase(F, args); xcd_barrier(bar); }
    if (IN(4)) { p4_phase(F, args); } SEAM(4);
    if (IN(5)) {
        { pg8::Gemm g{(const pg8::bf16_t*)(ws + WS_OR), (const pg8::bf16_t*)(ws + WS_WRO), 8192, 2048, 2048}; pg8::StaticOrder S; S.init(8192, 2048, F.G, (int)blockIdx.x);
          pg8::EpiGate<0> E{(const pg8::bf16_t*)(ws + WS_GA), (float*)(ws + WS_YT), (pg8::bf16_t*)(ws + WS_MG)};
          pg8::gemm_phase<pg8::EpiGate<0>, pg8::StaticOrder, true, true>(F.lds, g, S, E); }
        { pg8::Gemm g{(const pg8::bf16_t*)(ws + WS_OH), (const pg8::bf16_t*)(ws + WS_WHO), 8192, 2048, 1024}; pg8::StaticOrder S; S.init(8192, 2048, F.G, (int)blockIdx.x);
          pg8::EpiGate<1> E{(const pg8::bf16_t*)(ws + WS_GB), (float*)(ws + WS_YT), (pg8::bf16_t*)(ws + WS_MG)};
          pg8::gemm_phase<pg8::EpiGate<1>, pg8::StaticOrder, true, true>(F.lds, g, S, E); }
        mini::outproj(F);
    } SEAM(5);
    if (IN(6)) {
        pg8::Gemm g{(const pg8::bf16_t*)(ws + WS_MG), (const pg8::bf16_t*)(ws + WS_WOUT), 8192, 2048, 2048}; pg8::StaticOrder S; S.init(8192, 2048, F.G, (int)blockIdx.x);
        pg8::EpiResid E{args.in[0], args.in[1], args.out, (pg8::bf16_t*)(ws + WS_X1B), (float*)(F.ctl + CW_SS1)};
        pg8::gemm_phase<pg8::EpiResid, pg8::StaticOrder, true, true>(F.lds, g, S, E);
        mini::resid(F, (const pg8::bf16_t*)(ws + WS_MG) + 8192ull * 2048, (const pg8::bf16_t*)(ws + WS_WOUT), 2048, args.in[1], args.out + OUT_YS, (pg8::bf16_t*)(ws + WS_X1B) + 8192ull * 2048, (float*)(F.ctl + CW_SS1) + 8192);
    } SEAM(6);
    if (IN(7)) {
        pg8::Gemm g{(const pg8::bf16_t*)(ws + WS_X1B), (const pg8::bf16_t*)(ws + WS_WFI), 8192, 2 * DFF, 2048}; pg8::StaticOrder S; S.init(8192, 2 * DFF, F.G, (int)blockIdx.x);
        pg8::EpiSwiglu E{(const float*)(F.ctl + CW_SS1), (pg8::bf16_t*)(ws + WS_ACT)};
        pg8::gemm_phase<pg8::EpiSwiglu, pg8::StaticOrder, true, true>(F.lds, g, S, E);
        mini::swiglu(F);
    } SEAM(7);
    if (IN(8)) {
        pg8::Gemm g{(const pg8::bf16_t*)(ws + WS_ACT), (const pg8::bf16_t*)(ws + WS_WFO), 8192, 2048, DFF}; pg8::StaticOrder S; S.init(8192, 2048, F.G, (int)blockIdx.x);
        pg8::EpiResid E{args.out, args.out + OUT_YS, args.out, nullptr, (float*)(F.ctl + CW_SS2)};
        pg8::gemm_phase<pg8::EpiResid, pg8::StaticOrder, true, true>(F.lds, g, S, E);
        mini::resid(F, (const pg8::bf16_t*)(ws + WS_ACT) + 8192ull * DFF, (const pg8::bf16_t*)(ws + WS_WFO), DFF, args.out + OUT_YS, args.out + OUT_YS, nullptr, (float*)(F.ctl + CW_SS2) + 8192);
    } SEAM(8);
    if (IN(9)) {
        const int gw = F.vcu * NWAVES + F.wave, NGW = F.G * NWAVES; const float* SS2 = (const float*)(F.ctl + CW_SS2);
        for (int m = gw; m < MROWS; m += NGW) { f32x4* xr = (f32x4*)(args.out + (size_t)m * 2048) + F.lane; const f32x4* gn = (const f32x4*)args.in[14] + F.lane;
            const float rr = 1.0f / sqrtf(SS2[m] * (1.0f / 2048.0f) + EPS);
#pragma unroll
            for (int j = 0; j < 8; ++j) xr[64 * j] = xr[64 * j] * rr * gn[64 * j]; }
    }
#undef IN
#undef SEAM
}
extern "C" void kernel_launch(void* const* d_in, const int* in_sizes, int n_in, void* d_out, int out_size, void* d_ws, size_t ws_size, hipStream_t stream) {
    static int grid = 0;
    if (grid == 0) {
        int dev = 0, cus = 0;
        if (ws_size < WS_END || n_in != 15) { fprintf(stderr, "kernel_launch: unexpected sizes (ws %zu, n_in %d)\n", ws_size, n_in); grid = -1; return; }
        if (hipGetDevice(&dev) != hipSuccess || hipDeviceGetAttribute(&cus, hipDeviceAttributeMultiprocessorCount, dev) != hipSuccess) { grid = -1; return; }
        if (hipFuncSetAttribute((const void*)mk_fwd, hipFuncAttributeMaxDynamicSharedMemorySize, LDS_BYTES) != hipSuccess) { fprintf(stderr, "kernel_launch: hipFuncSetAttribute failed\n"); grid = -1; return; }
        int per_cu = 0; (void)hipOccupancyMaxActiveBlocksPerMultiprocessor(&per_cu, (const void*)mk_fwd, NWAVES * 64, LDS_BYTES); (void)hipGetLastError();
        if (per_cu < 1) { fprintf(stderr, "kernel_launch: occupancy query says %d blocks per CU; nothing launched\n", per_cu); grid = -1; return; }
        grid = cus;
    }
    if (grid < 0) return;
    (void)hipMemsetAsync((char*)d_ws + WS_CTL, 0, CTL_ZERO_BYTES, stream);
    Args a{};
    for (int i = 0; i < 15; ++i) a.in[i] = (const float*)d_in[i];
    a.out = (float*)d_out; a.ws = (unsigned char*)d_ws; a.use_bar = 1; a.ph_lo = 0; a.ph_hi = 10;
    hipLaunchKernelGGL(mk_fwd, dim3(grid), dim3(NWAVES * 64), LDS_BYTES, stream, a);
}
```

Before: 1.651 ms.

## Fuse chunk state computation with cross-chunk scan in persistent units

Before, separate per-chunk work items computed local K^T V states (retention and HGRN2), wrote them to fp32 workspace, and a later phase scanned them across chunks after a grid barrier. Now each unit owns a slice of the value dimension for one (batch, head) and loops over all 16 chunks, prefetching the next chunk's inputs into registers and carrying the running state in registers. It writes the bf16 prefix states and final states directly, which removes the p3 phase, one grid barrier and the fp32 intermediate traffic. Separately, LDS transposes are given a row-skew swizzle to reduce bank conflicts, and the sigmoid and log1p calls switch to rcp and __logf. The risk is that only 256 units now exist, each running 16 serial chunks, which may leave CUs underused; the fast log/rcp also lose some precision.

```diff
diff --git a/kernel.hip b/kernel.hip
--- a/kernel.hip
+++ b/kernel.hip
@@ -72,7 +72,7 @@
 __device__ __forceinline__ unsigned cvt_pk_bf16(float lo, float hi) { unsigned r; asm volatile("v_cvt_pk_bf16_f32 %0, %1, %2" : "=v"(r) : "v"(lo), "v"(hi)); return r; }
 typedef float f32x2 __attribute__((ext_vector_type(2)));
 typedef unsigned u32x2 __attribute__((ext_vector_type(2)));
-__device__ __forceinline__ float sigm(float x) { return 1.0f / (1.0f + __expf(-x)); }
+__device__ __forceinline__ float sigm(float x) { return __builtin_amdgcn_rcpf(1.0f + __expf(-x)); }
 __device__ __forceinline__ f32x4 silu4(f32x4 v) { f32x4 o; o[0] = v[0] * sigm(v[0]); o[1] = v[1] * sigm(v[1]); o[2] = v[2] * sigm(v[2]); o[3] = v[3] * sigm(v[3]); return o; }
 __device__ __forceinline__ f32x4 sigm4(f32x4 v) { f32x4 o; o[0] = sigm(v[0]); o[1] = sigm(v[1]); o[2] = sigm(v[2]); o[3] = sigm(v[3]); return o; }
 __device__ __forceinline__ u32x4 pack8(f32x4 v0, f32x4 v1) { u32x4 w; w.x = cvt_pk_bf16(v0[0], v0[1]); w.y = cvt_pk_bf16(v0[2], v0[3]); w.z = cvt_pk_bf16(v1[0], v1[1]); w.w = cvt_pk_bf16(v1[2], v1[3]); return w; }
@@ -434,86 +434,110 @@
 #define MFMA16(a, b, c) __builtin_amdgcn_mfma_f32_16x16x32_bf16((a), (b), (c), 0, 0, 0)
 constexpr int TP = 136;
 constexpr size_t OUT_YS = 8192ull * 2048, OUT_SRP = 8320ull * 2048, OUT_SHP = OUT_SRP + 4ull * 8 * 128 * 256, OUT_SRS = OUT_SHP + 4ull * 8 * 128 * 128, OUT_SHS = OUT_SRS + 128ull * 8 * 128 * 256;
+__device__ __forceinline__ int tsw(int r, int m) { return r * TP + ((r >> 3) << 3) + m; }
+__device__ __forceinline__ int tsw64(int r, int m) { return r * 72 + ((r >> 3) << 3) + m; }
+constexpr int TSZ128 = 128 * TP + 128, TSZ64R = 64 * TP + 64, TSZ32R = 32 * TP + 32, TSZ256 = 256 * TP + 256, TSZ64T = 128 * 72 + 128;
 __device__ __forceinline__ float lg2gamma(int h) { return log2f(1.0f - exp2f(-5.0f - (float)h)); }
 __device__ __forceinline__ float bfe(const v4u& w, int j) { const unsigned x = w[j >> 1]; return __uint_as_float((j & 1) ? (x & 0xffff0000u) : (x << 16)); }
 __device__ __forceinline__ bf16x8 pack_f8(const float* v) { v4u w; w.x = pk2(v[0], v[1]); w.y = pk2(v[2], v[3]); w.z = pk2(v[4], v[5]); w.w = pk2(v[6], v[7]); return __builtin_bit_cast(bf16x8, w); }
 
-__device__ __forceinline__ void p2_ret_item(Frame& F, int item) {
+__device__ __forceinline__ void p2_ret_unit(Frame& F, int u) {
     unsigned char* ws = F.ws;
-    const int c = item & 15, h = (item >> 4) & 7, b = item >> 7, r0 = b * 2048 + c * 128;
-    const int w = F.wave, l15 = F.lane & 15, g = F.lane >> 4;
-    LAS bf16* KT = (LAS bf16*)F.lds; LAS bf16* VT = KT + 128 * TP;
+    const int es = u & 3, h = (u >> 2) & 7, b = u >> 5;
+    const int w = F.wave, l15 = F.lane & 15, g = F.lane >> 4, et = w & 3, dh = w >> 2;
+    LAS bf16* KT = (LAS bf16*)F.lds; LAS bf16* VT = KT + TSZ128;
     const bf16* Kg = (const bf16*)(ws + WS_K); const bf16* Vg = (const bf16*)(ws + WS_V);
     const float* COS = (const float*)(ws + WS_COS); const float* SIN = (const float*)(ws + WS_SIN);
-    const float lg = lg2gamma(h);
-    __syncthreads();
-#pragma unroll
-    for (int i = 0; i < 2; ++i) { const int u = F.tid + 512 * i, m = u & 127, d0 = (u >> 7) * 8;
-        const bf16* kp = Kg + (size_t)(r0 + m) * 1024 + h * 128 + d0; const v4u a = *(const v4u*)kp, bb = *(const v4u*)(kp + 64);
-        const int pos = c * 128 + m; const f32x4 c0 = *(const f32x4*)(COS + pos * 64 + d0), c1 = *(const f32x4*)(COS + pos * 64 + d0 + 4), s0 = *(const f32x4*)(SIN + pos * 64 + d0), s1 = *(const f32x4*)(SIN + pos * 64 + d0 + 4);
-        const float dec = exp2f((float)(127 - m) * lg);
-#pragma unroll
-        for (int j = 0; j < 8; ++j) { const float x1 = bfe(a, j), x2 = bfe(bb, j), cj = j < 4 ? c0[j & 3] : c1[j & 3], sj = j < 4 ? s0[j & 3] : s1[j & 3];
-            KT[(d0 + j) * TP + m] = (bf16)f2bf((x1 * cj - x2 * sj) * dec); KT[(64 + d0 + j) * TP + m] = (bf16)f2bf((x2 * cj + x1 * sj) * dec); } }
-#pragma unroll
-    for (int i = 0; i < 8; ++i) { const int u = F.tid + 512 * i, m = u & 127, e0 = (u >> 7) * 8;
-        const v4u a = *(const v4u*)(Vg + (size_t)(r0 + m) * 2048 + h * 256 + e0);
-#pragma unroll
-        for (int j = 0; j < 8; ++j) VT[(e0 + j) * TP + m] = (bf16)((a[j >> 1] >> (16 * (j & 1))) & 0xffffu); }
-    __syncthreads();
-    f32x4 acc[8][2];
-#pragma unroll
-    for (int dt = 0; dt < 8; ++dt) { acc[dt][0] = (f32x4){0.f, 0.f, 0.f, 0.f}; acc[dt][1] = (f32x4){0.f, 0.f, 0.f, 0.f}; }
-#pragma unroll
-    for (int ks = 0; ks < 4; ++ks) {
-        const bf16x8 b0 = *(const LAS bf16x8*)&VT[(32 * w + l15) * TP + 32 * ks + 8 * g], b1 = *(const LAS bf16x8*)&VT[(32 * w + 16 + l15) * TP + 32 * ks + 8 * g];
-#pragma unroll
-        for (int dt = 0; dt < 8; ++dt) { const bf16x8 af = *(const LAS bf16x8*)&KT[(16 * dt + l15) * TP + 32 * ks + 8 * g];
-            acc[dt][0] = MFMA16(af, b0, acc[dt][0]); acc[dt][1] = MFMA16(af, b1, acc[dt][1]); } }
-    float* out = (float*)(ws + WS_KVLOC) + (size_t)item * 256 * 128;
-#pragma unroll
-    for (int dt = 0; dt < 8; ++dt)
-#pragma unroll
-        for (int et = 0; et < 2; ++et) *(f32x4*)(out + (32 * w + 16 * et + l15) * 128 + 16 * dt + 4 * g) = acc[dt][et];
-}
-__device__ __forceinline__ void p2_hg_item(Frame& F, int item) {
+    const float lg = lg2gamma(h), cd = exp2f(128.0f * lg);
+    const int dc = F.tid & 7, m0 = F.tid >> 3;
+    v4u ka[2], kb[2], va[2]; f32x4 cc[2][2], sn[2][2];
+#define P2R_LOAD(c) do { _Pragma("unroll") for (int _i = 0; _i < 2; ++_i) { const int _m = m0 + 64 * _i, _r = b * 2048 + (c) * 128 + _m, _pos = (c) * 128 + _m, _d0 = 8 * dc; \
+        const bf16* _kp = Kg + (size_t)_r * 1024 + h * 128 + _d0; ka[_i] = *(const v4u*)_kp; kb[_i] = *(const v4u*)(_kp + 64); va[_i] = *(const v4u*)(Vg + (size_t)_r * 2048 + h * 256 + 64 * es + _d0); \
+        cc[_i][0] = *(const f32x4*)(COS + _pos * 64 + _d0); cc[_i][1] = *(const f32x4*)(COS + _pos * 64 + _d0 + 4); sn[_i][0] = *(const f32x4*)(SIN + _pos * 64 + _d0); sn[_i][1] = *(const f32x4*)(SIN + _pos * 64 + _d0 + 4); } } while (0)
+    f32x4 S[4];
+#pragma unroll
+    for (int j = 0; j < 4; ++j) S[j] = (f32x4){0.f, 0.f, 0.f, 0.f};
+    const float dec2[2] = {exp2f((float)(127 - m0) * lg), exp2f((float)(63 - m0) * lg)};
+    P2R_LOAD(0);
+    for (int c = 0; c < 16; ++c) {
+        __syncthreads();
+#pragma unroll
+        for (int i = 0; i < 2; ++i) { const int m = m0 + 64 * i; const float dec = dec2[i];
+            LAS bf16* k1 = KT + tsw(8 * dc, m); LAS bf16* k2 = KT + tsw(64 + 8 * dc, m); LAS bf16* vt = VT + tsw(8 * dc, m);
+#pragma unroll
+            for (int j = 0; j < 8; ++j) { const float x1 = bfe(ka[i], j), x2 = bfe(kb[i], j), cj = cc[i][j >> 2][j & 3], sj = sn[i][j >> 2][j & 3];
+                k1[j * TP] = (bf16)f2bf((x1 * cj - x2 * sj) * dec); k2[j * TP] = (bf16)f2bf((x2 * cj + x1 * sj) * dec);
+                vt[j * TP] = (bf16)((va[i][j >> 1] >> (16 * (j & 1))) & 0xffffu); } }
+        if (c + 1 < 16) P2R_LOAD(c + 1);
+        __syncthreads();
+        f32x4 kv[4];
+#pragma unroll
+        for (int j = 0; j < 4; ++j) kv[j] = (f32x4){0.f, 0.f, 0.f, 0.f};
+#pragma unroll
+        for (int ks = 0; ks < 4; ++ks) { const bf16x8 bfr = *(const LAS bf16x8*)&VT[tsw(16 * et + l15, 32 * ks + 8 * g)];
+#pragma unroll
+            for (int j = 0; j < 4; ++j) { const bf16x8 af = *(const LAS bf16x8*)&KT[tsw(16 * (4 * dh + j) + l15, 32 * ks + 8 * g)]; kv[j] = MFMA16(af, bfr, kv[j]); } }
+        bf16* st = (bf16*)(ws + WS_SRT) + ((size_t)((b * 8 + h) * 16 + c) * 256 + 64 * es + 16 * et + l15) * 128 + 64 * dh + 4 * g;
+#pragma unroll
+        for (int j = 0; j < 4; ++j) { v2u p; p.x = pk2(S[j][0], S[j][1]); p.y = pk2(S[j][2], S[j][3]); *(v2u*)(st + 16 * j) = p; S[j] = S[j] * cd + kv[j]; }
+    }
+#undef P2R_LOAD
+    float* fo = F.out + OUT_SRP + ((size_t)(b * 8 + h) * 128 + 64 * dh + 4 * g) * 256 + 64 * es + 16 * et + l15;
+#pragma unroll
+    for (int j = 0; j < 4; ++j)
+#pragma unroll
+        for (int reg = 0; reg < 4; ++reg) fo[(size_t)(16 * j + reg) * 256] = S[j][reg];
+}
+__device__ __forceinline__ void p2_hg_unit(Frame& F, int u) {
     unsigned char* ws = F.ws;
-    const int sc = item & 15, h = (item >> 4) & 7, b = item >> 7, r0 = b * 2048 + sc * 128;
-    const int w = F.wave, l15 = F.lane & 15, g = F.lane >> 4;
-    LAS bf16* KT = (LAS bf16*)F.lds; LAS bf16* VT = KT + 128 * TP; LAS float* LQ = (LAS float*)(VT + 128 * TP);
-    const float* Z = (const float*)(ws + WS_LOGF); const bf16* HI = (const bf16*)(ws + WS_HI); const float* LB = (const float*)(ws + WS_LB);
-    __syncthreads();
-    const int d = F.tid & 127, q = F.tid >> 7; const float oml = 1.0f - LB[h * 128 + d];
-    float lf[32], kin[32]; float L = 0.f;
-#pragma unroll
-    for (int i = 0; i < 32; ++i) { const float z = Z[(size_t)(r0 + 32 * q + i) * 1024 + h * 128 + d]; kin[i] = oml / (1.0f + __expf(z)); lf[i] = log1pf(-kin[i]); L += lf[i]; }
-    LQ[q * 128 + d] = L;
-#pragma unroll
-    for (int i = 0; i < 4; ++i) { const int u = F.tid + 512 * i, m = u & 127, e0 = (u >> 7) * 8;
-        const v4u a = *(const v4u*)(HI + (size_t)(r0 + m) * 1024 + h * 128 + e0);
-#pragma unroll
-        for (int j = 0; j < 8; ++j) VT[(e0 + j) * TP + m] = (bf16)((a[j >> 1] >> (16 * (j & 1))) & 0xffffu); }
-    __syncthreads();
-    float run = 0.f;
-#pragma unroll
-    for (int q2 = 1; q2 < 4; ++q2) if (q2 > q) run += LQ[q2 * 128 + d];
-#pragma unroll
-    for (int blk = 3; blk >= 0; --blk) { float v[8];
-#pragma unroll
-        for (int jj = 7; jj >= 0; --jj) { const int i = 8 * blk + jj; v[jj] = kin[i] * __expf(run); run += lf[i]; }
-        *(LAS bf16x8*)&KT[d * TP + 32 * q + 8 * blk] = pack_f8(v); }
-    if (q == 0) ((float*)(ws + WS_BTOT))[item * 128 + d] = run;
-    __syncthreads();
-    f32x4 acc[8];
-#pragma unroll
-    for (int dt = 0; dt < 8; ++dt) acc[dt] = (f32x4){0.f, 0.f, 0.f, 0.f};
-#pragma unroll
-    for (int ks = 0; ks < 4; ++ks) { const bf16x8 b0 = *(const LAS bf16x8*)&VT[(16 * w + l15) * TP + 32 * ks + 8 * g];
-#pragma unroll
-        for (int dt = 0; dt < 8; ++dt) { const bf16x8 af = *(const LAS bf16x8*)&KT[(16 * dt + l15) * TP + 32 * ks + 8 * g]; acc[dt] = MFMA16(af, b0, acc[dt]); } }
-    float* out = (float*)(ws + WS_HSLOC) + (size_t)item * 128 * 128;
-#pragma unroll
-    for (int dt = 0; dt < 8; ++dt) *(f32x4*)(out + (16 * w + l15) * 128 + 16 * dt + 4 * g) = acc[dt];
+    const int es = u & 3, h = (u >> 2) & 7, b = u >> 5;
+    const int w = F.wave, l15 = F.lane & 15, g = F.lane >> 4, et = w & 1, dp = w >> 1;
+    LAS bf16* KT = (LAS bf16*)F.lds; LAS bf16* VT = KT + TSZ128; LAS float* LQ = (LAS float*)(VT + TSZ32R); LAS float* BT = LQ + 4 * 128;
+    const float* Z = (const float*)(ws + WS_LOGF); const bf16* HI = (const bf16*)(ws + WS_HI);
+    const int d = F.tid & 127, q = F.tid >> 7; const float oml = 1.0f - ((const float*)(ws + WS_LB))[h * 128 + d];
+    float z[32]; v4u va;
+#define P2H_LOAD(sc) do { const int _r0 = b * 2048 + (sc) * 128; _Pragma("unroll") for (int _i = 0; _i < 32; ++_i) z[_i] = Z[(size_t)(_r0 + 32 * q + _i) * 1024 + h * 128 + d]; \
+        va = *(const v4u*)(HI + (size_t)(_r0 + (F.tid >> 2)) * 1024 + h * 128 + 32 * es + 8 * (F.tid & 3)); } while (0)
+    f32x4 S[2]; S[0] = (f32x4){0.f, 0.f, 0.f, 0.f}; S[1] = (f32x4){0.f, 0.f, 0.f, 0.f};
+    P2H_LOAD(0);
+    for (int sc = 0; sc < 16; ++sc) {
+        float lf[32], kin[32]; float L = 0.f;
+#pragma unroll
+        for (int i = 0; i < 32; ++i) { kin[i] = oml * __builtin_amdgcn_rcpf(1.0f + __expf(z[i])); lf[i] = __logf(1.0f - kin[i]); L += lf[i]; }
+        __syncthreads();
+        LQ[q * 128 + d] = L;
+#pragma unroll
+        for (int j = 0; j < 8; ++j) VT[tsw(8 * (F.tid & 3), F.tid >> 2) + j * TP] = (bf16)((va[j >> 1] >> (16 * (j & 1))) & 0xffffu);
+        if (sc + 1 < 16) P2H_LOAD(sc + 1);
+        __syncthreads();
+        float run = 0.f;
+#pragma unroll
+        for (int q2 = 1; q2 < 4; ++q2) if (q2 > q) run += LQ[q2 * 128 + d];
+#pragma unroll
+        for (int blk = 3; blk >= 0; --blk) { float v[8];
+#pragma unroll
+            for (int jj = 7; jj >= 0; --jj) { const int i = 8 * blk + jj; v[jj] = kin[i] * __expf(run); run += lf[i]; }
+            *(LAS bf16x8*)&KT[tsw(d, 32 * q + 8 * blk)] = pack_f8(v); }
+        if (q == 0) BT[d] = run;
+        __syncthreads();
+        f32x4 hs[2]; hs[0] = (f32x4){0.f, 0.f, 0.f, 0.f}; hs[1] = (f32x4){0.f, 0.f, 0.f, 0.f};
+#pragma unroll
+        for (int ks = 0; ks < 4; ++ks) { const bf16x8 bfr = *(const LAS bf16x8*)&VT[tsw(16 * et + l15, 32 * ks + 8 * g)];
+#pragma unroll
+            for (int j = 0; j < 2; ++j) { const bf16x8 af = *(const LAS bf16x8*)&KT[tsw(16 * (2 * dp + j) + l15, 32 * ks + 8 * g)]; hs[j] = MFMA16(af, bfr, hs[j]); } }
+        bf16* st = (bf16*)(ws + WS_SHT) + ((size_t)((b * 8 + h) * 16 + sc) * 128 + 32 * es + 16 * et + l15) * 128 + 32 * dp + 4 * g;
+#pragma unroll
+        for (int j = 0; j < 2; ++j) { v2u p; p.x = pk2(S[j][0], S[j][1]); p.y = pk2(S[j][2], S[j][3]); *(v2u*)(st + 16 * j) = p;
+            const f32x4 bt = *(const LAS f32x4*)&BT[16 * (2 * dp + j) + 4 * g];
+#pragma unroll
+            for (int reg = 0; reg < 4; ++reg) S[j][reg] = S[j][reg] * __expf(bt[reg]) + hs[j][reg]; }
+    }
+#undef P2H_LOAD
+    float* fo = F.out + OUT_SHP + ((size_t)(b * 8 + h) * 128 + 32 * dp + 4 * g) * 128 + 32 * es + 16 * et + l15;
+#pragma unroll
+    for (int j = 0; j < 2; ++j)
+#pragma unroll
+        for (int reg = 0; reg < 4; ++reg) fo[(size_t)(16 * j + reg) * 128] = S[j][reg];
 }
 __device__ __forceinline__ void p2_sret_all(Frame& F, const Args& A) {
     unsigned char* ws = F.ws;
@@ -595,45 +619,9 @@
 #ifndef PROBE_SUB
 #define PROBE_SUB -1
 #endif
-    for (int rep = 0; rep < (PROBE_SUB == 20 ? 2 : 1); ++rep) for (int it = F.vcu; it < 512; it += F.G) p2_ret_item(F, it);
-    for (int rep = 0; rep < (PROBE_SUB == 21 ? 2 : 1); ++rep) for (int it = F.vcu; it < 512; it += F.G) p2_hg_item(F, it);
+    for (int rep = 0; rep < (PROBE_SUB == 20 ? 2 : 1); ++rep) for (int u = F.vcu; u < 256; u += F.G) { if (u < 128) p2_ret_unit(F, u); else p2_hg_unit(F, u - 128); }
     for (int rep = 0; rep < (PROBE_SUB == 22 ? 2 : 1); ++rep) p2_sret_all(F, A);
     for (int rep = 0; rep < (PROBE_SUB == 23 ? 2 : 1); ++rep) p2_shg_all(F, A);
-}
-__device__ __forceinline__ void p3_phase(Frame& F) {
-    unsigned char* ws = F.ws;
-    LAS float* TR = (LAS float*)F.lds;
-    const int el = F.tid >> 5, d4 = F.tid & 31;
-    for (int u = F.vcu; u < 32 * 16 + 32 * 8; u += F.G) {
-        const bool ret = u < 512; const int uu = ret ? u : u - 512; const int bh = ret ? uu >> 4 : uu >> 3, e = 16 * (ret ? uu & 15 : uu & 7) + el;
-        f32x4 S = (f32x4){0.f, 0.f, 0.f, 0.f};
-        if (ret) {
-            const float cd = exp2f(128.0f * lg2gamma(bh & 7));
-            const float* kv = (const float*)(ws + WS_KVLOC) + ((size_t)bh * 16 * 256 + e) * 128 + 4 * d4; bf16* st = (bf16*)(ws + WS_SRT) + ((size_t)bh * 16 * 256 + e) * 128 + 4 * d4;
-            f32x4 x[16];
-#pragma unroll
-            for (int c = 0; c < 16; ++c) x[c] = *(const f32x4*)(kv + (size_t)c * 256 * 128);
-#pragma unroll
-            for (int c = 0; c < 16; ++c) { v2u p; p.x = pk2(S[0], S[1]); p.y = pk2(S[2], S[3]); *(v2u*)(st + (size_t)c * 256 * 128) = p; S = S * cd + x[c]; }
-        } else {
-            const float* hs = (const float*)(ws + WS_HSLOC) + ((size_t)bh * 16 * 128 + e) * 128 + 4 * d4; bf16* st = (bf16*)(ws + WS_SHT) + ((size_t)bh * 16 * 128 + e) * 128 + 4 * d4;
-            const float* bt = (const float*)(ws + WS_BTOT) + (size_t)bh * 16 * 128 + 4 * d4;
-            f32x4 x[16], bb[16];
-#pragma unroll
-            for (int c = 0; c < 16; ++c) { x[c] = *(const f32x4*)(hs + (size_t)c * 128 * 128); bb[c] = *(const f32x4*)(bt + c * 128); }
-#pragma unroll
-            for (int c = 0; c < 16; ++c) { v2u p; p.x = pk2(S[0], S[1]); p.y = pk2(S[2], S[3]); *(v2u*)(st + (size_t)c * 128 * 128) = p;
-                S[0] = S[0] * __expf(bb[c][0]) + x[c][0]; S[1] = S[1] * __expf(bb[c][1]) + x[c][1]; S[2] = S[2] * __expf(bb[c][2]) + x[c][2]; S[3] = S[3] * __expf(bb[c][3]) + x[c][3]; }
-        }
-        __syncthreads();
-#pragma unroll
-        for (int i = 0; i < 4; ++i) TR[(4 * d4 + i) * 17 + el] = S[i];
-        __syncthreads();
-        { const int d = F.tid >> 2, q = F.tid & 3; const LAS float* t = TR + d * 17 + 4 * q; const f32x4 o = (f32x4){t[0], t[1], t[2], t[3]};
-          const int e0 = 16 * (ret ? uu & 15 : uu & 7) + 4 * q;
-          float* fo = ret ? F.out + OUT_SRP + ((size_t)bh * 128 + d) * 256 + e0 : F.out + OUT_SHP + ((size_t)bh * 128 + d) * 128 + e0;
-          *(f32x4*)fo = o; }
-    }
 }
 __device__ __forceinline__ void p4_ret_item(Frame& F, int item) {
     unsigned char* ws = F.ws;
@@ -653,10 +641,11 @@
         for (int j = 0; j < 8; ++j) { const float x1 = bfe(a, j), x2 = bfe(bb, j), cj = j < 4 ? c0[j & 3] : c1[j & 3], sj = j < 4 ? s0[j & 3] : s1[j & 3]; o1[j] = x1 * cj - x2 * sj; o2[j] = x2 * cj + x1 * sj; }
         *(LAS bf16x8*)&KS[m * TP + d0] = pack_f8(o1); *(LAS bf16x8*)&KS[m * TP + 64 + d0] = pack_f8(o2); }
 #pragma unroll
-    for (int i = 0; i < 8; ++i) { const int u = F.tid + 512 * i, m = u & 127, e0 = (u >> 7) * 8;
+    for (int i = 0; i < 8; ++i) { const int u = F.tid + 512 * i, e0 = (u & 31) * 8, m = u >> 5;
         const v4u a = *(const v4u*)(Vg + (size_t)(r0 + m) * 2048 + h * 256 + e0);
-#pragma unroll
-        for (int j = 0; j < 8; ++j) VT[(e0 + j) * TP + m] = (bf16)((a[j >> 1] >> (16 * (j & 1))) & 0xffffu); }
+        LAS bf16* vt = VT + tsw(e0, m);
+#pragma unroll
+        for (int j = 0; j < 8; ++j) vt[j * TP] = (bf16)((a[j >> 1] >> (16 * (j & 1))) & 0xffffu); }
     bf16x8 qf[4];
     { const int n = 16 * w + l15, pos = c * 128 + n; const bf16* qp = Qg + (size_t)(r0 + n) * 1024 + h * 128 + 8 * g;
       const v4u a0 = *(const v4u*)qp, a1 = *(const v4u*)(qp + 32), a2 = *(const v4u*)(qp + 64), a3 = *(const v4u*)(qp + 96);
@@ -700,8 +689,7 @@
 #pragma unroll
     for (int s = 0; s < 4; ++s) if (2 * s <= w) {
 #pragma unroll
-        for (int et = 0; et < 16; ++et) { const LAS bf16* vp = &VT[(16 * et + l15) * TP + 32 * s + 4 * g];
-            const bf16x4v lo = *(const LAS bf16x4v*)vp, hi = *(const LAS bf16x4v*)(vp + 16);
+        for (int et = 0; et < 16; ++et) { const bf16x4v lo = *(const LAS bf16x4v*)&VT[tsw(16 * et + l15, 32 * s + 4 * g)], hi = *(const LAS bf16x4v*)&VT[tsw(16 * et + l15, 32 * s + 16 + 4 * g)];
             const bf16x8 vf = __builtin_shufflevector(lo, hi, 0, 1, 2, 3, 4, 5, 6, 7); O[et] = MFMA16(pf[s], vf, O[et]); } }
     float ss[4] = {0.f, 0.f, 0.f, 0.f};
 #pragma unroll
@@ -724,7 +712,7 @@
     LAS bf16* KP = QP + 64 * TP;
     LAS bf16* KU = KP + 64 * TP;
     LAS bf16* VT = KU + 128 * 72;
-    LAS float* E15 = (LAS float*)(VT + 128 * 72);
+    LAS float* E15 = (LAS float*)(VT + TSZ64T);
     LAS float* OB = E15 + 4 * 128;
     const float* Z = (const float*)(ws + WS_LOGF); const bf16* HQ = (const bf16*)(ws + WS_HQ); const bf16* HI = (const bf16*)(ws + WS_HI); const float* LB = (const float*)(ws + WS_LB);
     f32x4 S[8];
@@ -738,7 +726,7 @@
           float kin[16], bcum[16]; float bb = 0.f;
 #pragma unroll
           for (int t = 0; t < 16; ++t) { const size_t ix = (size_t)(rh + 16 * sq + t) * 1024 + h * 128 + d; const float z = Z[ix]; const float q = bf2f(HQ[ix]);
-              kin[t] = oml / (1.0f + __expf(z)); bb += log1pf(-kin[t]); bcum[t] = bb;
+              kin[t] = oml * __builtin_amdgcn_rcpf(1.0f + __expf(z)); bb += __logf(1.0f - kin[t]); bcum[t] = bb;
               QP[(16 * sq + t) * TP + d] = (bf16)f2bf(q * __expf(bb)); KP[(16 * sq + t) * TP + d] = (bf16)f2bf(kin[t] * __expf(fminf(-bb, 80.0f))); }
           E15[sq * 128 + d] = __expf(bb);
           float v[8];
@@ -749,10 +737,11 @@
           for (int t = 0; t < 8; ++t) v[t] = kin[8 + t] * __expf(bb - bcum[8 + t]);
           *(LAS bf16x8*)&KU[d * 72 + 16 * sq + 8] = pack_f8(v); }
 #pragma unroll
-        for (int i = 0; i < 2; ++i) { const int u = F.tid + 512 * i, m = u & 63, e0 = (u >> 6) * 8;
+        for (int i = 0; i < 2; ++i) { const int u = F.tid + 512 * i, e0 = (u & 15) * 8, m = u >> 4;
             const v4u a = *(const v4u*)(HI + (size_t)(rh + m) * 1024 + h * 128 + e0);
-#pragma unroll
-            for (int j = 0; j < 8; ++j) VT[(e0 + j) * 72 + m] = (bf16)((a[j >> 1] >> (16 * (j & 1))) & 0xffffu); }
+            LAS bf16* vt = VT + tsw64(e0, m);
+#pragma unroll
+            for (int j = 0; j < 8; ++j) vt[j * 72] = (bf16)((a[j >> 1] >> (16 * (j & 1))) & 0xffffu); }
         __syncthreads();
         const bf16x8 zero8 = (bf16x8){0, 0, 0, 0, 0, 0, 0, 0};
 #pragma unroll
@@ -765,7 +754,7 @@
             for (int reg = 0; reg < 4; ++reg) { pv[reg] = (4 * g + reg) <= l15 ? at[reg] : 0.f; pv[4 + reg] = 0.f; }
             const bf16x8 pfr = pack_f8(pv);
             f32x4 o;
-            { const bf16x4v lo = *(const LAS bf16x4v*)&VT[(16 * w + l15) * 72 + 16 * sq + 4 * g]; const bf16x8 vf = __builtin_shufflevector(lo, (bf16x4v){0, 0, 0, 0}, 0, 1, 2, 3, 4, 5, 6, 7);
+            { const bf16x4v lo = *(const LAS bf16x4v*)&VT[tsw64(16 * w + l15, 16 * sq + 4 * g)]; const bf16x8 vf = __builtin_shufflevector(lo, (bf16x4v){0, 0, 0, 0}, 0, 1, 2, 3, 4, 5, 6, 7);
               const f32x4 z4 = {0.f, 0.f, 0.f, 0.f}; o = MFMA16(pfr, vf, z4); }
 #pragma unroll
             for (int ks = 0; ks < 4; ++ks) { float sv[8];
@@ -776,7 +765,7 @@
                 const bf16x8 qf = __builtin_shufflevector(lo, hi, 0, 1, 2, 3, 4, 5, 6, 7); o = MFMA16(qf, sf, o); }
 #pragma unroll
             for (int reg = 0; reg < 4; ++reg) OB[(16 * sq + 4 * g + reg) * 132 + 16 * w + l15] = o[reg];
-            const bf16x8 vu = g < 2 ? *(const LAS bf16x8*)&VT[(16 * w + l15) * 72 + 16 * sq + 8 * g] : zero8;
+            const bf16x8 vu = g < 2 ? *(const LAS bf16x8*)&VT[tsw64(16 * w + l15, 16 * sq + 8 * g)] : zero8;
 #pragma unroll
             for (int dt = 0; dt < 8; ++dt) { const f32x4 ed = *(const LAS f32x4*)&E15[sq * 128 + 16 * dt + 4 * g];
                 const bf16x8 kf = g < 2 ? *(const LAS bf16x8*)&KU[(16 * dt + l15) * 72 + 16 * sq + 8 * g] : zero8;
@@ -921,11 +910,9 @@
     if (IN(1)) P1_BODY SEAM(1);
     if (PROBE_REPEAT == 2) { p2_phase(F, args); xcd_barrier(bar); }
     if (IN(2)) { p2_phase(F, args); } SEAM(2);
-    if (PROBE_REPEAT == 3) { p3_phase(F); xcd_barrier(bar); }
-    if (IN(3)) { p3_phase(F); } SEAM(3);
-    if (PROBE_REPEAT == 4) { p4_phase(F, args); xcd_barrier(bar); }
-    if (IN(4)) { p4_phase(F, args); } SEAM(4);
-    if (IN(5)) {
+    if (PROBE_REPEAT == 3) { p4_phase(F, args); xcd_barrier(bar); }
+    if (IN(3)) { p4_phase(F, args); } SEAM(3);
+    if (IN(4)) {
         { pg8::Gemm g{(const pg8::bf16_t*)(ws + WS_OR), (const pg8::bf16_t*)(ws + WS_WRO), 8192, 2048, 2048}; pg8::StaticOrder S; S.init(8192, 2048, F.G, (int)blockIdx.x);
           pg8::EpiGate<0> E{(const pg8::bf16_t*)(ws + WS_GA), (float*)(ws + WS_YT), (pg8::bf16_t*)(ws + WS_MG)};
           pg8::gemm_phase<pg8::EpiGate<0>, pg8::StaticOrder, true, true>(F.lds, g, S, E); }
@@ -933,26 +920,26 @@
           pg8::EpiGate<1> E{(const pg8::bf16_t*)(ws + WS_GB), (float*)(ws + WS_YT), (pg8::bf16_t*)(ws + WS_MG)};
           pg8::gemm_phase<pg8::EpiGate<1>, pg8::StaticOrder, true, true>(F.lds, g, S, E); }
         mini::outproj(F);
-    } SEAM(5);
-    if (IN(6)) {
+    } SEAM(4);
+    if (IN(5)) {
         pg8::Gemm g{(const pg8::bf16_t*)(ws + WS_MG), (const pg8::bf16_t*)(ws + WS_WOUT), 8192, 2048, 2048}; pg8::StaticOrder S; S.init(8192, 2048, F.G, (int)blockIdx.x);
         pg8::EpiResid E{args.in[0], args.in[1], args.out, (pg8::bf16_t*)(ws + WS_X1B), (float*)(F.ctl + CW_SS1)};
         pg8::gemm_phase<pg8::EpiResid, pg8::StaticOrder, true, true>(F.lds, g, S, E);
         mini::resid(F, (const pg8::bf16_t*)(ws + WS_MG) + 8192ull * 2048, (const pg8::bf16_t*)(ws + WS_WOUT), 2048, args.in[1], args.out + OUT_YS, (pg8::bf16_t*)(ws + WS_X1B) + 8192ull * 2048, (float*)(F.ctl + CW_SS1) + 8192);
-    } SEAM(6);
-    if (IN(7)) {
+    } SEAM(5);
+    if (IN(6)) {
         pg8::Gemm g{(const pg8::bf16_t*)(ws + WS_X1B), (const pg8::bf16_t*)(ws + WS_WFI), 8192, 2 * DFF, 2048}; pg8::StaticOrder S; S.init(8192, 2 * DFF, F.G, (int)blockIdx.x);
         pg8::EpiSwiglu E{(const float*)(F.ctl + CW_SS1), (pg8::bf16_t*)(ws + WS_ACT)};
         pg8::gemm_phase<pg8::EpiSwiglu, pg8::StaticOrder, true, true>(F.lds, g, S, E);
         mini::swiglu(F);
-    } SEAM(7);
-    if (IN(8)) {
+    } SEAM(6);
+    if (IN(7)) {
         pg8::Gemm g{(const pg8::bf16_t*)(ws + WS_ACT), (const pg8::bf16_t*)(ws + WS_WFO), 8192, 2048, DFF}; pg8::StaticOrder S; S.init(8192, 2048, F.G, (int)blockIdx.x);
         pg8::EpiResid E{args.out, args.out + OUT_YS, args.out, nullptr, (float*)(F.ctl + CW_SS2)};
         pg8::gemm_phase<pg8::EpiResid, pg8::StaticOrder, true, true>(F.lds, g, S, E);
         mini::resid(F, (const pg8::bf16_t*)(ws + WS_ACT) + 8192ull * DFF, (const pg8::bf16_t*)(ws + WS_WFO), DFF, args.out + OUT_YS, args.out + OUT_YS, nullptr, (float*)(F.ctl + CW_SS2) + 8192);
-    } SEAM(8);
-    if (IN(9)) {
+    } SEAM(7);
+    if (IN(8)) {
         const int gw = F.vcu * NWAVES + F.wave, NGW = F.G * NWAVES; const float* SS2 = (const float*)(F.ctl + CW_SS2);
         for (int m = gw; m < MROWS; m += NGW) { f32x4* xr = (f32x4*)(args.out + (size_t)m * 2048) + F.lane; const f32x4* gn = (const f32x4*)args.in[14] + F.lane;
             const float rr = 1.0f / sqrtf(SS2[m] * (1.0f / 2048.0f) + EPS);
@@ -977,6 +964,6 @@
     (void)hipMemsetAsync((char*)d_ws + WS_CTL, 0, CTL_ZERO_BYTES, stream);
     Args a{};
     for (int i = 0; i < 15; ++i) a.in[i] = (const float*)d_in[i];
-    a.out = (float*)d_out; a.ws = (unsigned char*)d_ws; a.use_bar = 1; a.ph_lo = 0; a.ph_hi = 10;
+    a.out = (float*)d_out; a.ws = (unsigned char*)d_ws; a.use_bar = 1; a.ph_lo = 0; a.ph_hi = 9;
     hipLaunchKernelGGL(mk_fwd, dim3(grid), dim3(NWAVES * 64), LDS_BYTES, stream, a);
 }
```

Result: faster. 1.572 ms (-4.8%).
